# Optimization experiments

Measured on AMD Instinct MI355X. Metric: run time of the kernel, lower is better.

Reference implementation:

```python
"""Hybrid decoder trunk: interleaved HGRN2 gated linear recurrence and short gated convolution token mixers, each followed by a causal conv-GLU channel mixer.

Inputs: x (BATCH, SEQ, D_MODEL) float32 plus stacked per-layer parameters.
Output: (BATCH, SEQ, D_MODEL) final-RMSNorm'd residual stream.
Layer i uses token mixer (i mod 2): 0 = HGRN2, 1 = short gated conv. All mixers are causal.
"""
import jax, jax.numpy as jnp
from jax import lax

D_MODEL = 2048
BATCH = 2
SEQ = 4096
DEPTH = 2

N_MIXERS = 2
HGRN_EXPAND = 128
HGRN_HEADS = D_MODEL // HGRN_EXPAND
HGRN_F_DIM = HGRN_HEADS * HGRN_EXPAND
HGRN_I_DIM = D_MODEL
HGRN_HEAD_I = HGRN_I_DIM // HGRN_HEADS
CHUNK = 64
CONV_WIDTH = 3
D_FF = 5632
EPS = 1e-6
N_HGRN = (DEPTH + 1) // 2
N_SC = DEPTH // 2


def rms_norm(x, w):
    x32 = x.astype(jnp.float32)
    y = x32 * lax.rsqrt(jnp.mean(x32 * x32, axis=-1, keepdims=True) + EPS)
    return (y * w.astype(jnp.float32)).astype(x.dtype)


def causal_dwconv(u, w):
    """Depthwise causal conv over positions. u: (B, T, C), w: (K, C); y_t = sum_k w[k] * u_{t-K+1+k}."""
    K = w.shape[0]
    T = u.shape[1]
    up = jnp.pad(u, ((0, 0), (K - 1, 0), (0, 0)))
    return sum(up[:, k:k + T] * w[k] for k in range(K))


def chunked_gated_recurrence(q, k, v, logf):
    """S_t = diag(f_t) S_{t-1} + k_t v_t^T, o_t = S_t^T q_t, in chunkwise form.
    q, k, logf: (B, T, H, dk) float32; v: (B, T, H, dv). Returns (B, T, H*dv)."""
    B, T, H, dk = q.shape
    dv = v.shape[-1]
    n = T // CHUNK

    def to_chunks(a):
        return a.reshape(B, n, CHUNK, H, a.shape[-1]).transpose(1, 0, 3, 2, 4)

    causal = jnp.tril(jnp.ones((CHUNK, CHUNK), dtype=bool))

    def step(S, inp):
        qc, kc, vc, gc = inp
        b = jnp.cumsum(gc, axis=2)
        rel = b[:, :, :, None, :] - b[:, :, None, :, :]
        rel = jnp.where(causal[:, :, None], rel, -jnp.inf)
        A = jnp.einsum('bhtd,bhsd,bhtsd->bhts', qc, kc, jnp.exp(rel))
        o = jnp.einsum('bhts,bhsv->bhtv', A, vc) + jnp.einsum('bhtd,bhdv->bhtv', qc * jnp.exp(b), S)
        b_last = b[:, :, -1:, :]
        S = jnp.exp(b_last[:, :, 0, :])[..., None] * S + jnp.einsum(
            'bhsd,bhsv->bhdv', kc * jnp.exp(b_last - b), vc)
        return S, o

    S0 = jnp.zeros((B, H, dk, dv), jnp.float32)
    _, o = lax.scan(step, S0, (to_chunks(q), to_chunks(k), to_chunks(v), to_chunks(logf)))
    return o.transpose(1, 0, 3, 2, 4).reshape(B, T, H * dv)


def hgrn2_mixer(xn, w_in, lb, out_gain, w_out):
    """HGRN2 token mixer. xn: (B, T, D); lb: (F,) per-layer forget-gate lower bound."""
    B, T, _ = xn.shape
    proj = xn @ w_in
    q, fr, v, g = jnp.split(proj, [HGRN_F_DIM, 2 * HGRN_F_DIM, 2 * HGRN_F_DIM + HGRN_I_DIM], axis=-1)
    q = jax.nn.silu(q.astype(jnp.float32)) * (HGRN_EXPAND ** -0.5)
    f = lb + (1.0 - lb) * jax.nn.sigmoid(fr.astype(jnp.float32))
    k = 1.0 - f
    logf = jnp.log(f)

    def heads(a, d):
        return a.reshape(B, T, HGRN_HEADS, d).astype(jnp.float32)

    o = chunked_gated_recurrence(heads(q, HGRN_EXPAND), heads(k, HGRN_EXPAND),
                                 heads(v, HGRN_HEAD_I), heads(logf, HGRN_EXPAND))
    o = rms_norm(o, out_gain) * jax.nn.silu(g.astype(jnp.float32))
    return (o @ w_out.astype(jnp.float32)).astype(xn.dtype)


def short_conv_mixer(xn, w_in, conv_w, w_out):
    """y = W_out( B * conv3( C * h ) ), [B, C, h] = W_in x."""
    proj = xn @ w_in
    gb, gc, h = jnp.split(proj, 3, axis=-1)
    y = gb * causal_dwconv(gc * h, conv_w)
    return y @ w_out


def conv_glu_ffn(xn, w_up, conv_w, w_down):
    """Gated MLP with causal depthwise conv between up-projection and activation."""
    u = causal_dwconv(xn @ w_up, conv_w)
    gate, val = jnp.split(u, 2, axis=-1)
    return (jax.nn.silu(gate) * val) @ w_down


def setup_inputs(seed: int = 0) -> dict:
    key = jax.random.key(seed)
    ks = jax.random.split(key, 16)
    f32 = jnp.float32

    def w(k, shape, fan_in):
        return jax.random.normal(k, shape, f32) * (fan_in ** -0.5)

    def gain(k, shape):
        return 1.0 + 0.02 * jax.random.normal(k, shape, f32)

    return {
        "x": jax.random.normal(ks[0], (BATCH, SEQ, D_MODEL), f32),
        "norm_mix": gain(ks[1], (DEPTH, D_MODEL)),
        "norm_ffn": gain(ks[2], (DEPTH, D_MODEL)),
        "hgrn_w_in": w(ks[3], (N_HGRN, D_MODEL, 2 * HGRN_F_DIM + 2 * HGRN_I_DIM), D_MODEL),
        "hgrn_lb_table": 0.1 * jax.random.normal(ks[4], (DEPTH + 1, HGRN_F_DIM), f32),
        "hgrn_out_norm": gain(ks[5], (N_HGRN, HGRN_I_DIM)),
        "hgrn_w_out": w(ks[6], (N_HGRN, HGRN_I_DIM, D_MODEL), HGRN_I_DIM),
        "sc_w_in": w(ks[7], (N_SC, D_MODEL, 3 * D_MODEL), D_MODEL),
        "sc_conv": w(ks[8], (N_SC, CONV_WIDTH, D_MODEL), CONV_WIDTH),
        "sc_w_out": w(ks[9], (N_SC, D_MODEL, D_MODEL), D_MODEL),
        "ffn_w_up": w(ks[10], (DEPTH, D_MODEL, 2 * D_FF), D_MODEL),
        "ffn_conv": w(ks[11], (DEPTH, CONV_WIDTH, 2 * D_FF), CONV_WIDTH),
        "ffn_w_down": w(ks[12], (DEPTH, D_FF, D_MODEL), D_FF),
        "final_norm": gain(ks[13], (D_MODEL,)),
    }


def reference(x, norm_mix, norm_ffn, hgrn_w_in, hgrn_lb_table, hgrn_out_norm, hgrn_w_out,
              sc_w_in, sc_conv, sc_w_out, ffn_w_up, ffn_conv, ffn_w_down, final_norm):
    lb_all = jnp.cumsum(jax.nn.softmax(hgrn_lb_table.astype(jnp.float32), axis=0), axis=0)
    h = x
    for i in range(DEPTH):
        j = i // N_MIXERS
        xn = rms_norm(h, norm_mix[i])
        if i % N_MIXERS == 0:
            mix = hgrn2_mixer(xn, hgrn_w_in[j], lb_all[i], hgrn_out_norm[j], hgrn_w_out[j])
        else:
            mix = short_conv_mixer(xn, sc_w_in[j], sc_conv[j], sc_w_out[j])
        h = h + mix.astype(h.dtype)
        h = h + conv_glu_ffn(rms_norm(h, norm_ffn[i]), ffn_w_up[i], ffn_conv[i], ffn_w_down[i]).astype(h.dtype)
    return rms_norm(h, final_norm)
```

## Files before the change

### kernel.hip

```cpp
#include <hip/hip_runtime.h>
#include <hip/hip_cooperative_groups.h>
#include <cstdio>
#include <cstdint>
namespace cg = cooperative_groups;
#ifndef MK_SINGLE
#define MK_SINGLE 1
#endif
namespace pg8 {
#define PG8_LAS __attribute__((address_space(3)))
typedef unsigned short bf16_t;
typedef short bf16x8 __attribute__((ext_vector_type(8)));
typedef float f32x4 __attribute__((ext_vector_type(4)));
typedef unsigned u32x4 __attribute__((ext_vector_type(4)));
constexpr int BM = 256, BK = 64, HALF = 128, HTB = HALF * BK * 2  , STAGE_BYTES = 8 * HTB, NXCD = 8, WGM = 8;

__host__ __device__ __forceinline__ int lds_byte(int r, int c) { const int st = (r >> 4) * 2 + (c >> 5), rr = r & 15, cc = c & 31, ob = rr * 64 + cc * 2; return st * 1024 + (ob ^ (((ob >> 9) & 1) << 5)); }
__host__ __device__ __forceinline__ void stage_rc(int b, int& R, int& C) { const int st = b / 1024, sb = b % 1024, swz = sb ^ (((sb >> 9) & 1) << 5); R = (st >> 1) * 16 + swz / 64; C = (st & 1) * 32 + (swz % 64) / 2; }
__host__ __device__ __forceinline__ int perm32(int rho) { const int n = rho >> 4, i = rho & 15; return 8 * (i >> 2) + 4 * n + (i & 3); }

struct Unit { int pm, pn; };
struct Gemm { const bf16_t* A; const bf16_t* Bt; int M, N, K; };

struct StaticOrder {
    int nM, nN, nwg, G, c;
    __host__ __device__ void init(int M, int N, int G_, int c_) { nM = M / BM; nN = N / BM; nwg = nM * nN; G = G_; c = c_; }
    __host__ __device__ bool next(int i, Unit& u) const {
        const long L = (long)i * G + c; if (L >= nwg) return false;
        int wgid = (int)L; { const int q = nwg / NXCD, r = nwg % NXCD, xcd = wgid % NXCD, off = wgid / NXCD; wgid = (xcd < r ? xcd * (q + 1) : r * (q + 1) + (xcd - r) * q) + off; }
        const int nig = WGM * nN, gid = wgid / nig, fm = gid * WGM, gsz = (nM - fm) < WGM ? (nM - fm) : WGM;
        u.pm = fm + ((wgid % nig) % gsz); u.pn = (wgid % nig) / gsz; return true;
    }
    __device__ __forceinline__ void a_ready(const Unit&) const {}
    __device__ __forceinline__ void done(const Unit&) const {}
};
__device__ __forceinline__ unsigned cvt_pk_bf16(float lo, float hi) { unsigned r; asm volatile("v_cvt_pk_bf16_f32 %0, %1, %2" : "=v"(r) : "v"(lo), "v"(hi)); return r; }
template <int mode, int KC_> struct Epi {
    static constexpr bool PERM = true, AFTER_DRAIN = false; static constexpr int KC = KC_;
    bf16_t* O; int ldc;
    float* out; const float* res; const float* ss;
    bf16_t* Q; float* LOGF; bf16_t* V; bf16_t* G; const float* lbt;
    __device__ __forceinline__ void operator()(const f32x4 (&acc)[2][2][4][2], const Unit& u, int wr, int wc, int fr_, int fq_) const {
        int l_; asm volatile("v_mbcnt_lo_u32_b32 %0, -1, 0\n\tv_mbcnt_hi_u32_b32 %0, -1, %0" : "=v"(l_));
        const int fr = l_ & 15, fq = l_ >> 4; (void)fr_; (void)fq_;
        const int row0 = u.pm * BM + wr * 64 + fr;
        if constexpr (mode == 0) {
            const int col0 = u.pn * BM + wc * 32 + 8 * fq;
#pragma unroll
            for (int ai = 0; ai < 2; ++ai)
#pragma unroll
                for (int m = 0; m < 4; ++m) { bf16_t* rowp = O + (size_t)(row0 + ai * HALF + m * 16) * ldc + col0;
#pragma unroll
                    for (int bj = 0; bj < 2; ++bj) { const f32x4 v0 = acc[ai][bj][m][0], v1 = acc[ai][bj][m][1];
                        u32x4 w; w.x = cvt_pk_bf16(v0[0], v0[1]); w.y = cvt_pk_bf16(v0[2], v0[3]); w.z = cvt_pk_bf16(v1[0], v1[1]); w.w = cvt_pk_bf16(v1[2], v1[3]);
                        *(u32x4*)(rowp + bj * HALF) = w; } }
        } else if constexpr (mode == 1) {
            const int col0 = u.pn * BM + wc * 32 + 8 * fq;
#pragma unroll
            for (int ai = 0; ai < 2; ++ai)
#pragma unroll
                for (int m = 0; m < 4; ++m) { const int row = row0 + ai * HALF + m * 16; const size_t off = (size_t)row * 2048 + col0;
                    float sc = 1.0f;
                    if (ss) { const f32x4* sp = (const f32x4*)(ss + (size_t)row * 16); const f32x4 a = sp[0], b = sp[1], c = sp[2], d = sp[3];
                        const float t = ((a[0] + a[1]) + (a[2] + a[3])) + ((b[0] + b[1]) + (b[2] + b[3])) + ((c[0] + c[1]) + (c[2] + c[3])) + ((d[0] + d[1]) + (d[2] + d[3]));
                        sc = __builtin_amdgcn_rsqf(t * (1.0f / 2048.0f) + 1e-6f); }
#pragma unroll
                    for (int bj = 0; bj < 2; ++bj) { const f32x4 r0 = *(const f32x4*)(res + off + bj * HALF), r1 = *(const f32x4*)(res + off + bj * HALF + 4);
                        *(f32x4*)(out + off + bj * HALF) = r0 + acc[ai][bj][m][0] * sc; *(f32x4*)(out + off + bj * HALF + 4) = r1 + acc[ai][bj][m][1] * sc; }
                    asm volatile("" ::: "memory"); }
        } else {
            const int sec = u.pn >> 3, col0 = (u.pn & 7) * BM + wc * 32 + 8 * fq;
            if (sec == 2) {
#pragma unroll
                for (int ai = 0; ai < 2; ++ai)
#pragma unroll
                    for (int m = 0; m < 4; ++m) { bf16_t* rowp = V + (size_t)(row0 + ai * HALF + m * 16) * 2048 + col0;
#pragma unroll
                        for (int bj = 0; bj < 2; ++bj) { const f32x4 v0 = acc[ai][bj][m][0], v1 = acc[ai][bj][m][1];
                            u32x4 w; w.x = cvt_pk_bf16(v0[0], v0[1]); w.y = cvt_pk_bf16(v0[2], v0[3]); w.z = cvt_pk_bf16(v1[0], v1[1]); w.w = cvt_pk_bf16(v1[2], v1[3]);
                            *(u32x4*)(rowp + bj * HALF) = w; } }
            } else if (sec == 1) {
                f32x4 lb[2][2];
#pragma unroll
                for (int bj = 0; bj < 2; ++bj)
#pragma unroll
                    for (int n = 0; n < 2; ++n) { const float* p = lbt + col0 + bj * HALF + 4 * n; const f32x4 t0 = *(const f32x4*)p, t1 = *(const f32x4*)(p + 2048), t2 = *(const f32x4*)(p + 4096);
#pragma unroll
                        for (int j = 0; j < 4; ++j) { const float mx = fmaxf(t0[j], fmaxf(t1[j], t2[j])); const float e0 = __expf(t0[j] - mx), e1 = __expf(t1[j] - mx), e2 = __expf(t2[j] - mx); lb[bj][n][j] = e0 / (e0 + e1 + e2); } }
#pragma unroll
                for (int ai = 0; ai < 2; ++ai)
#pragma unroll
                    for (int m = 0; m < 4; ++m) { float* rowp = LOGF + (size_t)(row0 + ai * HALF + m * 16) * 2048 + col0;
#pragma unroll
                        for (int bj = 0; bj < 2; ++bj)
#pragma unroll
                            for (int n = 0; n < 2; ++n) { f32x4 o;
#pragma unroll
                                for (int j = 0; j < 4; ++j) { const float a = acc[ai][bj][m][n][j]; const float sg = __builtin_amdgcn_rcpf(1.0f + __expf(-a)); const float l = lb[bj][n][j]; o[j] = __logf(l + (1.0f - l) * sg); }
                                *(f32x4*)(rowp + bj * HALF + 4 * n) = o; } }
            } else {
                bf16_t* base = sec == 0 ? Q : G; const float sc = sec == 0 ? 0.08838834764831845f : 1.0f;
#pragma unroll
                for (int ai = 0; ai < 2; ++ai)
#pragma unroll
                    for (int m = 0; m < 4; ++m) { bf16_t* rowp = base + (size_t)(row0 + ai * HALF + m * 16) * 2048 + col0;
#pragma unroll
                        for (int bj = 0; bj < 2; ++bj) { f32x4 v0 = acc[ai][bj][m][0], v1 = acc[ai][bj][m][1];
#pragma unroll
                            for (int j = 0; j < 4; ++j) { v0[j] = v0[j] * sc * __builtin_amdgcn_rcpf(1.0f + __expf(-v0[j])); v1[j] = v1[j] * sc * __builtin_amdgcn_rcpf(1.0f + __expf(-v1[j])); }
                            u32x4 w; w.x = cvt_pk_bf16(v0[0], v0[1]); w.y = cvt_pk_bf16(v0[2], v0[3]); w.z = cvt_pk_bf16(v1[0], v1[1]); w.w = cvt_pk_bf16(v1[2], v1[3]);
                            *(u32x4*)(rowp + bj * HALF) = w; } }
            }
        }
    }
};

template <class Epi, class Sched, bool ALIGN_EPI = false, bool SP2 = false>
__device__ __forceinline__ void gemm_phase(PG8_LAS unsigned char* lds, const Gemm g, const Sched& S, const Epi& E, const int wid) {
    int lane_; asm volatile("v_mbcnt_lo_u32_b32 %0, -1, 0\n\tv_mbcnt_hi_u32_b32 %0, -1, %0" : "=v"(lane_));
    const int lane = lane_, tid = wid * 64 + lane, wr = wid >> 2, wc = wid & 3, fr = lane & 15, fq = lane >> 4;
    constexpr int K = Epi::KC, nt = K / BK;
    unsigned voffA[2], voffB[2];
#pragma unroll
    for (int i = 0; i < 2; ++i) { int R, C; stage_rc(tid * 16 + i * 8192, R, C); const int Rb = Epi::PERM ? ((R & ~31) + perm32(R & 31)) : R;
        voffA[i] = (unsigned)(R * K + C) * 2u; voffB[i] = (unsigned)(Rb * K + C) * 2u; }
    const size_t kstep = (size_t)(BK * 2);
    const size_t hstep = (size_t)HALF * K * 2;
    const size_t tstep = 2 * hstep;
    const unsigned ldsw = (unsigned)wid * 1024u;
    const int aoff = lds_byte(wr * 64 + fr, fq * 8), boff = lds_byte(wc * 32 + fr, fq * 8);
#define PG8_SA(b, h) (((b) * 2 + (h)) * HTB)
#define PG8_SB(b, h) ((4 + (b) * 2 + (h)) * HTB)
#define PG8_STAGE(bufoff, gbase, voff) do { _Pragma("unroll") for (int _i = 0; _i < 2; ++_i) \
        __builtin_amdgcn_global_load_lds((const unsigned*)((const char*)(gbase) + (voff)[_i]), (PG8_LAS unsigned*)(lds + (bufoff) + ldsw + _i * 8192), 16, 0, 0); } while (0)
#define PG8_LDA(dst, b, h) do { _Pragma("unroll") for (int m = 0; m < 4; ++m) _Pragma("unroll") for (int k = 0; k < 2; ++k) dst[m][k] = *(const PG8_LAS bf16x8*)(lds + PG8_SA(b, h) + aoff + m * 2048 + k * 1024); } while (0)
#define PG8_LDB(dst, b, h) do { _Pragma("unroll") for (int n = 0; n < 2; ++n) _Pragma("unroll") for (int k = 0; k < 2; ++k) dst[n][k] = *(const PG8_LAS bf16x8*)(lds + PG8_SB(b, h) + boff + n * 2048 + k * 1024); } while (0)
#define PG8_MMA(ai, bj, At, Bt) do { __builtin_amdgcn_s_setprio(1); _Pragma("unroll") for (int m = 0; m < 4; ++m) _Pragma("unroll") for (int n = 0; n < 2; ++n) _Pragma("unroll") for (int k = 0; k < 2; ++k) \
        acc[ai][bj][m][n] = __builtin_amdgcn_mfma_f32_16x16x32_bf16(Bt[n][k], At[m][k], acc[ai][bj][m][n], 0, 0, 0); __builtin_amdgcn_s_setprio(0); } while (0)
#define PG8_WAIT_V(n) asm volatile("s_waitcnt vmcnt(" #n ")" ::: "memory")
#define PG8_WAIT_L(n) asm volatile("s_waitcnt lgkmcnt(" #n ")" ::: "memory")
#define PG8_BAR __builtin_amdgcn_s_barrier()
#define PG8_SCHED __builtin_amdgcn_sched_barrier(0)
    Unit cur, nxt; int ui = 0;
    if (!S.next(0, cur)) return;
    f32x4 acc[2][2][4][2];
#pragma unroll
    for (int a = 0; a < 2; ++a)
#pragma unroll
        for (int b = 0; b < 2; ++b)
#pragma unroll
            for (int m = 0; m < 4; ++m)
#pragma unroll
                for (int n = 0; n < 2; ++n) acc[a][b][m][n] = (f32x4){0.f, 0.f, 0.f, 0.f};
    bf16x8 At[4][2], B0[2][2], B1[2][2];
    const char* cA = (const char*)g.A + (size_t)cur.pm * tstep; const char* cB = (const char*)g.Bt + (size_t)cur.pn * tstep;
    S.a_ready(cur);
    if constexpr (SP2) {
        PG8_STAGE(PG8_SB(0, 0), cB, voffB); PG8_STAGE(PG8_SB(0, 1), cB + hstep, voffB); PG8_STAGE(PG8_SA(0, 0), cA, voffA); PG8_STAGE(PG8_SA(0, 1), cA + hstep, voffA);
        if (wr == 1) PG8_BAR;
        PG8_WAIT_V(2); PG8_BAR;
        PG8_STAGE(PG8_SB(1, 0), cB + kstep, voffB); PG8_STAGE(PG8_SA(1, 0), cA + kstep, voffA); PG8_STAGE(PG8_SB(1, 1), cB + hstep + kstep, voffB);
        PG8_WAIT_V(6); PG8_BAR;
    } else {
        PG8_STAGE(PG8_SB(0, 0), cB, voffB); PG8_STAGE(PG8_SA(0, 0), cA, voffA); PG8_STAGE(PG8_SB(0, 1), cB + hstep, voffB); PG8_STAGE(PG8_SA(0, 1), cA + hstep, voffA);
        if (wr == 1) PG8_BAR;
        PG8_WAIT_V(4); PG8_BAR;
        PG8_STAGE(PG8_SB(1, 0), cB + kstep, voffB); PG8_STAGE(PG8_SA(1, 0), cA + kstep, voffA); PG8_STAGE(PG8_SB(1, 1), cB + hstep + kstep, voffB);
        PG8_WAIT_V(6); PG8_BAR;
    }
    for (;;) {
        const bool has_next = S.next(ui + 1, nxt);
        const char* nA = has_next ? (const char*)g.A + (size_t)nxt.pm * tstep : cA; const char* nB = has_next ? (const char*)g.Bt + (size_t)nxt.pn * tstep : cB;
        for (int t = 0; t < nt; t += 2) {
            const bool last = (t == nt - 2);
            const char* a1 = cA + (size_t)(t + 1) * kstep;
            const char* a2 = last ? nA : cA + (size_t)(t + 2) * kstep; const char* b2 = last ? nB : cB + (size_t)(t + 2) * kstep;
            const char* a3 = a2 + kstep; const char* b3 = b2 + kstep;
            if (last && has_next) S.a_ready(nxt);
            if constexpr (SP2) {
            PG8_LDB(B0, 0, 0); PG8_LDB(B1, 0, 1); PG8_SCHED; PG8_LDA(At, 0, 0); PG8_STAGE(PG8_SA(1, 1), a1 + hstep, voffA);
            PG8_WAIT_V(8); PG8_WAIT_L(0); PG8_BAR; PG8_MMA(0, 0, At, B0); PG8_MMA(0, 1, At, B1); PG8_BAR; PG8_SCHED;
            PG8_LDA(At, 0, 1); PG8_STAGE(PG8_SB(0, 0), b2, voffB); PG8_STAGE(PG8_SB(0, 1), b2 + hstep, voffB); PG8_STAGE(PG8_SA(0, 0), a2, voffA);
            PG8_WAIT_V(8); PG8_WAIT_L(0); PG8_BAR; PG8_MMA(1, 0, At, B0); PG8_MMA(1, 1, At, B1); PG8_BAR; PG8_SCHED;
            PG8_LDB(B0, 1, 0); PG8_LDB(B1, 1, 1); PG8_SCHED; PG8_LDA(At, 1, 0); PG8_STAGE(PG8_SA(0, 1), a2 + hstep, voffA);
            PG8_WAIT_V(8); PG8_WAIT_L(0); PG8_BAR; PG8_MMA(0, 0, At, B0); PG8_MMA(0, 1, At, B1); PG8_BAR; PG8_SCHED;
            PG8_LDA(At, 1, 1); PG8_STAGE(PG8_SB(1, 0), b3, voffB); PG8_STAGE(PG8_SB(1, 1), b3 + hstep, voffB); PG8_STAGE(PG8_SA(1, 0), a3, voffA);
            PG8_WAIT_V(8); PG8_WAIT_L(0); PG8_BAR; PG8_MMA(1, 0, At, B0); PG8_MMA(1, 1, At, B1); PG8_BAR; PG8_SCHED;
            } else {
            PG8_LDB(B0, 0, 0); PG8_SCHED; PG8_LDA(At, 0, 0); PG8_STAGE(PG8_SA(1, 1), a1 + hstep, voffA);
            PG8_WAIT_L(8); PG8_BAR; PG8_WAIT_L(0); PG8_MMA(0, 0, At, B0); PG8_BAR; PG8_SCHED;
            PG8_LDB(B1, 0, 1); PG8_STAGE(PG8_SB(0, 0), b2, voffB);
            PG8_BAR; PG8_WAIT_L(0); PG8_MMA(0, 1, At, B1); PG8_BAR;
            PG8_LDA(At, 0, 1); PG8_STAGE(PG8_SA(0, 0), a2, voffA);
            PG8_BAR; PG8_WAIT_L(0); PG8_MMA(1, 0, At, B0); PG8_BAR; PG8_SCHED;
            PG8_STAGE(PG8_SB(0, 1), b2 + hstep, voffB);
            PG8_WAIT_V(6); PG8_BAR; PG8_MMA(1, 1, At, B1); PG8_BAR;
            PG8_LDB(B0, 1, 0); PG8_SCHED; PG8_LDA(At, 1, 0); PG8_STAGE(PG8_SA(0, 1), a2 + hstep, voffA);
            PG8_WAIT_L(8); PG8_BAR; PG8_WAIT_L(0); PG8_MMA(0, 0, At, B0); PG8_BAR; PG8_SCHED;
            PG8_LDB(B1, 1, 1); PG8_STAGE(PG8_SB(1, 0), b3, voffB);
            PG8_BAR; PG8_WAIT_L(0); PG8_MMA(0, 1, At, B1); PG8_BAR;
            PG8_LDA(At, 1, 1); PG8_STAGE(PG8_SA(1, 0), a3, voffA);
            PG8_BAR; PG8_WAIT_L(0); PG8_MMA(1, 0, At, B0); PG8_BAR; PG8_SCHED;
            PG8_STAGE(PG8_SB(1, 1), b3 + hstep, voffB);
            PG8_WAIT_V(6); PG8_BAR; PG8_MMA(1, 1, At, B1); PG8_BAR;
            }
        }
        if constexpr (ALIGN_EPI) { if (wr == 0) PG8_BAR; }
        if constexpr (!Epi::AFTER_DRAIN) { E(acc, cur, wr, wc, fr, fq); S.done(cur); }
        if (!has_next) break;
#pragma unroll
        for (int a = 0; a < 2; ++a)
#pragma unroll
            for (int b = 0; b < 2; ++b)
#pragma unroll
                for (int m = 0; m < 4; ++m)
#pragma unroll
                    for (int n = 0; n < 2; ++n) acc[a][b][m][n] = (f32x4){0.f, 0.f, 0.f, 0.f};
        cur = nxt; cA = nA; cB = nB; ++ui;
        if constexpr (ALIGN_EPI) { if (wr == 1) PG8_BAR; }
    }
    PG8_WAIT_V(0);
    if constexpr (!ALIGN_EPI) { if (wr == 0) PG8_BAR; }
    PG8_BAR;
    if constexpr (Epi::AFTER_DRAIN) { E.fused(acc, cur, wr, wc, fr, fq, lds, wid, lane); S.done(cur); }
#undef PG8_SA
#undef PG8_SB
#undef PG8_STAGE
#undef PG8_LDA
#undef PG8_LDB
#undef PG8_MMA
#undef PG8_WAIT_V
#undef PG8_WAIT_L
#undef PG8_BAR
#undef PG8_SCHED
}
}

#define LAS __attribute__((address_space(3)))
typedef unsigned short bf16;
typedef short bf16x8 __attribute__((ext_vector_type(8)));
typedef float f32x4 __attribute__((ext_vector_type(4)));
typedef unsigned u32x4 __attribute__((ext_vector_type(4)));
typedef unsigned u32x2 __attribute__((ext_vector_type(2)));
constexpr int NWAVES = 8, NTHR = 512;
constexpr int SEQ = 4096, D = 2048, M = 8192, HD = 128, FF = 5632, NIN = 8192, NSC = 6144, NUP = 11264;
constexpr int NTASK = 2048;
constexpr float EPS = 1e-6f;
constexpr int LDS_BYTES = 147456;

constexpr size_t MiB = 1u << 20;
constexpr size_t WS_WIN = 1 * MiB, WS_WOH = WS_WIN + 32 * MiB, WS_WUP0 = WS_WOH + 8 * MiB, WS_WUP1 = WS_WUP0 + 44 * MiB, WS_WDN0 = WS_WUP1 + 44 * MiB, WS_WDN1 = WS_WDN0 + 22 * MiB,
                 WS_WSI = WS_WDN1 + 22 * MiB, WS_WSO = WS_WSI + 24 * MiB, WS_XN = WS_WSO + 8 * MiB, WS_R = WS_XN + 32 * MiB;
constexpr size_t WS_Q = WS_R, WS_LOGF = WS_Q + 32 * MiB  , WS_V = WS_LOGF + 64 * MiB  , WS_G = WS_V + 32 * MiB, WS_UT = WS_G + 32 * MiB, WS_SP = WS_UT + 128 * MiB,
                 WS_DEC = WS_SP + 64 * MiB, WS_SS = WS_DEC + 1 * MiB, WS_R_END = WS_SS + 1 * MiB;
constexpr size_t WS_U = WS_R, WS_ACT = WS_U + 176 * MiB;
constexpr size_t WS_P2 = WS_R, WS_Y = WS_P2 + 96 * MiB;
constexpr size_t WS_END = WS_R_END;
static_assert(WS_ACT + 88 * MiB <= WS_END && WS_Y + 32 * MiB <= WS_END, "ws map");

__device__ __forceinline__ unsigned pk_bf16(float lo, float hi) { return pg8::cvt_pk_bf16(lo, hi); }
__device__ __forceinline__ float bf_lo(unsigned w) { return __uint_as_float(w << 16); }
__device__ __forceinline__ float bf_hi(unsigned w) { return __uint_as_float(w & 0xffff0000u); }
__device__ __forceinline__ float bf1(bf16 h) { return __uint_as_float(((unsigned)h) << 16); }
__device__ __forceinline__ float wave_sum(float v) {
#pragma unroll
    for (int o = 1; o < 64; o <<= 1) v += __shfl_xor(v, o);
    return v;
}
__device__ __forceinline__ int lane_id() { int l; asm volatile("v_mbcnt_lo_u32_b32 %0, -1, 0\n\tv_mbcnt_hi_u32_b32 %0, -1, %0" : "=v"(l)); return l; }
__device__ __forceinline__ float silu_f(float a) { return a * __builtin_amdgcn_rcpf(1.0f + __expf(-a)); }

__device__ __forceinline__ void p0_transpose_item(const float* W, int K, int N, bf16* WT, LAS float* scr, int item, int lane) {
    const int nblk = N / 32, kb = item / nblk, nb = item % nblk, k0 = 64 * kb, n0 = 32 * nb;
#pragma unroll 8
    for (int i = 0; i < 32; ++i) { const int kk = 2 * i + (lane >> 5); scr[kk * 33 + (lane & 31)] = W[(size_t)(k0 + kk) * N + n0 + (lane & 31)]; }
    asm volatile("s_waitcnt lgkmcnt(0)" ::: "memory");
    const int c = lane & 7;
#pragma unroll
    for (int j = 0; j < 4; ++j) { const int n = (lane >> 3) + 8 * j; const LAS float* s = scr + (8 * c) * 33 + n;
        u32x4 o; o.x = pk_bf16(s[0 * 33], s[1 * 33]); o.y = pk_bf16(s[2 * 33], s[3 * 33]); o.z = pk_bf16(s[4 * 33], s[5 * 33]); o.w = pk_bf16(s[6 * 33], s[7 * 33]);
        *(u32x4*)(WT + (size_t)(n0 + n) * K + k0 + 8 * c) = o; }
    asm volatile("s_waitcnt lgkmcnt(0)" ::: "memory");
}

__device__ __forceinline__ void rms_row_bf16(const float* xrow, const float* w, bf16* orow, int lane) {
    const f32x4* xr = (const f32x4*)xrow + lane; const f32x4* wr = (const f32x4*)w + lane;
    f32x4 v[8]; float s = 0.f;
#pragma unroll
    for (int j = 0; j < 8; ++j) { v[j] = xr[64 * j]; s += (v[j][0] * v[j][0] + v[j][1] * v[j][1]) + (v[j][2] * v[j][2] + v[j][3] * v[j][3]); }
    const float rstd = __builtin_amdgcn_rsqf(wave_sum(s) * (1.0f / D) + EPS);
    u32x2* o8 = (u32x2*)orow + lane;
#pragma unroll
    for (int j = 0; j < 8; ++j) { const f32x4 g = wr[64 * j]; u32x2 o; o.x = pk_bf16(v[j][0] * rstd * g[0], v[j][1] * rstd * g[1]); o.y = pk_bf16(v[j][2] * rstd * g[2], v[j][3] * rstd * g[3]); o8[64 * j] = o; }
}
__device__ __forceinline__ void rms_row_f32(const float* xrow, const float* w, float* orow, int lane) {
    const f32x4* xr = (const f32x4*)xrow + lane; const f32x4* wr = (const f32x4*)w + lane;
    f32x4 v[8]; float s = 0.f;
#pragma unroll
    for (int j = 0; j < 8; ++j) { v[j] = xr[64 * j]; s += (v[j][0] * v[j][0] + v[j][1] * v[j][1]) + (v[j][2] * v[j][2] + v[j][3] * v[j][3]); }
    const float rstd = __builtin_amdgcn_rsqf(wave_sum(s) * (1.0f / D) + EPS);
    f32x4* o = (f32x4*)orow + lane;
#pragma unroll
    for (int j = 0; j < 8; ++j) { const f32x4 g = wr[64 * j]; o[64 * j] = v[j] * rstd * g; }
}

__device__ __forceinline__ void unpack8(const u32x4 w, float (&f)[8]) { f[0] = bf_lo(w.x); f[1] = bf_hi(w.x); f[2] = bf_lo(w.y); f[3] = bf_hi(w.y); f[4] = bf_lo(w.z); f[5] = bf_hi(w.z); f[6] = bf_lo(w.w); f[7] = bf_hi(w.w); }
__device__ __forceinline__ void load8f(const float* p, float (&f)[8]) { const f32x4 a = *(const f32x4*)p, b = *(const f32x4*)(p + 4); f[0] = a[0]; f[1] = a[1]; f[2] = a[2]; f[3] = a[3]; f[4] = b[0]; f[5] = b[1]; f[6] = b[2]; f[7] = b[3]; }
__device__ __forceinline__ void conv_glu_phase(const bf16* U, const float* cw  , bf16* ACT, int gtid, int gthreads) {
    constexpr int NCG = FF / 8, RS = 16, NSEG = M / RS;
    for (int it = gtid; it < NCG * NSEG; it += gthreads) {
        const int jg = it % NCG, seg = it / NCG, c0 = jg * 8, t0 = seg * RS;
        float wg[3][8], wv[3][8];
#pragma unroll
        for (int k = 0; k < 3; ++k) { load8f(cw + k * NUP + c0, wg[k]); load8f(cw + k * NUP + FF + c0, wv[k]); }
        float g2[8], g1[8], v2[8], v1[8];
        if ((t0 & (SEQ - 1)) == 0) {
#pragma unroll
            for (int j = 0; j < 8; ++j) { g2[j] = 0.f; g1[j] = 0.f; v2[j] = 0.f; v1[j] = 0.f; }
        } else {
            unpack8(*(const u32x4*)(U + (size_t)(t0 - 2) * NUP + c0), g2); unpack8(*(const u32x4*)(U + (size_t)(t0 - 1) * NUP + c0), g1);
            unpack8(*(const u32x4*)(U + (size_t)(t0 - 2) * NUP + FF + c0), v2); unpack8(*(const u32x4*)(U + (size_t)(t0 - 1) * NUP + FF + c0), v1);
        }
#pragma unroll 4
        for (int r = 0; r < RS; ++r) {
            float g0[8], v0[8];
            unpack8(*(const u32x4*)(U + (size_t)(t0 + r) * NUP + c0), g0); unpack8(*(const u32x4*)(U + (size_t)(t0 + r) * NUP + FF + c0), v0);
            float o[8];
#pragma unroll
            for (int j = 0; j < 8; ++j) { const float cgv = wg[0][j] * g2[j] + wg[1][j] * g1[j] + wg[2][j] * g0[j]; const float cvv = wv[0][j] * v2[j] + wv[1][j] * v1[j] + wv[2][j] * v0[j];
                o[j] = silu_f(cgv) * cvv; g2[j] = g1[j]; g1[j] = g0[j]; v2[j] = v1[j]; v1[j] = v0[j]; }
            u32x4 w; w.x = pk_bf16(o[0], o[1]); w.y = pk_bf16(o[2], o[3]); w.z = pk_bf16(o[4], o[5]); w.w = pk_bf16(o[6], o[7]);
            *(u32x4*)(ACT + (size_t)(t0 + r) * FF + c0) = w;
        }
    }
}
__device__ __forceinline__ void short_conv_phase(const bf16* P2, const float* cw  , bf16* Y, int gtid, int gthreads) {
    constexpr int NCG = D / 8, RS = 16, NSEG = M / RS;
    for (int it = gtid; it < NCG * NSEG; it += gthreads) {
        const int jg = it % NCG, seg = it / NCG, c0 = jg * 8, t0 = seg * RS;
        float w3[3][8];
#pragma unroll
        for (int k = 0; k < 3; ++k) load8f(cw + k * D + c0, w3[k]);
        float z2[8], z1[8];
        if ((t0 & (SEQ - 1)) == 0) {
#pragma unroll
            for (int j = 0; j < 8; ++j) { z2[j] = 0.f; z1[j] = 0.f; }
        } else {
            float a[8], b[8];
            unpack8(*(const u32x4*)(P2 + (size_t)(t0 - 2) * NSC + D + c0), a); unpack8(*(const u32x4*)(P2 + (size_t)(t0 - 2) * NSC + 2 * D + c0), b);
#pragma unroll
            for (int j = 0; j < 8; ++j) z2[j] = a[j] * b[j];
            unpack8(*(const u32x4*)(P2 + (size_t)(t0 - 1) * NSC + D + c0), a); unpack8(*(const u32x4*)(P2 + (size_t)(t0 - 1) * NSC + 2 * D + c0), b);
#pragma unroll
            for (int j = 0; j < 8; ++j) z1[j] = a[j] * b[j];
        }
#pragma unroll 4
        for (int r = 0; r < RS; ++r) {
            float gb[8], a[8], b[8], o[8];
            const bf16* rp = P2 + (size_t)(t0 + r) * NSC + c0;
            unpack8(*(const u32x4*)rp, gb); unpack8(*(const u32x4*)(rp + D), a); unpack8(*(const u32x4*)(rp + 2 * D), b);
#pragma unroll
            for (int j = 0; j < 8; ++j) { const float z0 = a[j] * b[j]; o[j] = gb[j] * (w3[0][j] * z2[j] + w3[1][j] * z1[j] + w3[2][j] * z0); z2[j] = z1[j]; z1[j] = z0; }
            u32x4 w; w.x = pk_bf16(o[0], o[1]); w.y = pk_bf16(o[2], o[3]); w.z = pk_bf16(o[4], o[5]); w.w = pk_bf16(o[6], o[7]);
            *(u32x4*)(Y + (size_t)(t0 + r) * D + c0) = w;
        }
    }
}

__device__ __forceinline__ f32x4 mma_t(const bf16x8 a, const bf16x8 b, const f32x4 c) { return __builtin_amdgcn_mfma_f32_16x16x32_bf16(b, a, c, 0, 0, 0); }
constexpr int QE_LD = 136, KT_LD = 72;
constexpr int R1_QE = 0, R1_KE = R1_QE + 64 * QE_LD * 2, R1_KDT = R1_KE + 64 * QE_LD * 2, R1_VT = R1_KDT + 128 * KT_LD * 2, R1_AM = R1_VT + 128 * KT_LD * 2, R1_TOT = R1_AM + 64 * KT_LD * 2, R1_END = R1_TOT + 4 * 128 * 4;
static_assert(R1_END <= 131072, "R1 LDS");

__device__ __forceinline__ void r1_phase(unsigned char* lds, bf16* Q, const float* LOGF, const bf16* V, float* OINTRA, float* UT, float* DEC, int nblk, int blk, const int wid, const int lane) {
    const int tid = wid * 64 + lane, fr = lane & 15, fq = lane >> 4;
    bf16* sQE = (bf16*)(lds + R1_QE); bf16* sKE = (bf16*)(lds + R1_KE); bf16* sKDT = (bf16*)(lds + R1_KDT); bf16* sVT = (bf16*)(lds + R1_VT); bf16* sAM = (bf16*)(lds + R1_AM); float* sTOT = (float*)(lds + R1_TOT);
    const int seg = tid >> 7, d = tid & 127;
    for (int task = blk; task < NTASK; task += nblk) {
        const int bh = task >> 6, c = task & 63, b_ = bh >> 4, h = bh & 15, m0 = b_ * SEQ + c * 64;
        const size_t gbase = (size_t)(m0 + seg * 16) * D + h * HD + d;
        float lf[16], cs[16];
#pragma unroll
        for (int i = 0; i < 16; ++i) lf[i] = LOGF[gbase + (size_t)i * D];
        float run = 0.f;
#pragma unroll
        for (int i = 0; i < 16; ++i) { run += lf[i]; cs[i] = run; }
        sTOT[seg * 128 + d] = run;
        __syncthreads();
        const float t0 = sTOT[d], t1 = sTOT[128 + d], t2 = sTOT[256 + d], t3 = sTOT[384 + d];
        const float off = (seg > 0 ? t0 : 0.f) + (seg > 1 ? t1 : 0.f) + (seg > 2 ? t2 : 0.f);
        const float rref = t0 + t1, blast = (t0 + t1) + (t2 + t3);
        unsigned kdp[8], vtp[8];
#pragma unroll
        for (int i = 0; i < 16; i += 2) {
            float kd2[2]; unsigned short vraw[2];
#pragma unroll
            for (int e = 0; e < 2; ++e) { const int ii = i + e; const float bb = cs[ii] + off; const float qv = bf1(Q[gbase + (size_t)ii * D]); const float kk = 1.0f - __expf(lf[ii]);
                const float qe = qv * __expf(bb - rref), ke = kk * __expf(rref - bb); kd2[e] = kk * __expf(blast - bb);
                const int t = seg * 16 + ii;
                sQE[t * QE_LD + d] = (bf16)(pk_bf16(qe, 0.f) & 0xffffu); sKE[t * QE_LD + d] = (bf16)(pk_bf16(ke, 0.f) & 0xffffu);
                Q[gbase + (size_t)ii * D] = (bf16)(pk_bf16(qv * __expf(bb), 0.f) & 0xffffu);
                vraw[e] = V[gbase + (size_t)ii * D]; }
            kdp[i >> 1] = pk_bf16(kd2[0], kd2[1]); vtp[i >> 1] = (unsigned)vraw[0] | ((unsigned)vraw[1] << 16);
        }
        { u32x4 w0, w1; w0.x = kdp[0]; w0.y = kdp[1]; w0.z = kdp[2]; w0.w = kdp[3]; w1.x = kdp[4]; w1.y = kdp[5]; w1.z = kdp[6]; w1.w = kdp[7];
          *(u32x4*)(sKDT + d * KT_LD + seg * 16) = w0; *(u32x4*)(sKDT + d * KT_LD + seg * 16 + 8) = w1;
          w0.x = vtp[0]; w0.y = vtp[1]; w0.z = vtp[2]; w0.w = vtp[3]; w1.x = vtp[4]; w1.y = vtp[5]; w1.z = vtp[6]; w1.w = vtp[7];
          *(u32x4*)(sVT + d * KT_LD + seg * 16) = w0; *(u32x4*)(sVT + d * KT_LD + seg * 16 + 8) = w1; }
        if (seg == 0) DEC[(size_t)task * 128 + d] = __expf(blast);
        __syncthreads();
#pragma unroll
        for (int q = 0; q < 2; ++q) { const int id = wid * 2 + q, ti = id >> 2, sj = id & 3; f32x4 acc = {0.f, 0.f, 0.f, 0.f};
            if (sj <= ti) {
#pragma unroll
                for (int kk = 0; kk < 4; ++kk) { const bf16x8 a = *(const bf16x8*)(sQE + (ti * 16 + fr) * QE_LD + kk * 32 + fq * 8), b = *(const bf16x8*)(sKE + (sj * 16 + fr) * QE_LD + kk * 32 + fq * 8); acc = mma_t(a, b, acc); }
                const int t = ti * 16 + fr, s0 = sj * 16 + 4 * fq;
#pragma unroll
                for (int j = 0; j < 4; ++j) if (s0 + j > t) acc[j] = 0.f;
            }
            u32x2 w; w.x = pk_bf16(acc[0], acc[1]); w.y = pk_bf16(acc[2], acc[3]);
            *(u32x2*)(sAM + (ti * 16 + fr) * KT_LD + sj * 16 + 4 * fq) = w; }
        { const bf16x8 a0 = *(const bf16x8*)(sVT + (wid * 16 + fr) * KT_LD + fq * 8), a1 = *(const bf16x8*)(sVT + (wid * 16 + fr) * KT_LD + 32 + fq * 8);
          float* up = UT + (size_t)task * 16384 + (size_t)(wid * 16 + fr) * 128 + 4 * fq;
#pragma unroll
          for (int dj = 0; dj < 8; ++dj) { const bf16x8 b0 = *(const bf16x8*)(sKDT + (dj * 16 + fr) * KT_LD + fq * 8), b1 = *(const bf16x8*)(sKDT + (dj * 16 + fr) * KT_LD + 32 + fq * 8);
              f32x4 acc = {0.f, 0.f, 0.f, 0.f}; acc = mma_t(a0, b0, acc); acc = mma_t(a1, b1, acc); *(f32x4*)(up + dj * 16) = acc; } }
        __syncthreads();
        { const int ti = wid >> 1; const bf16x8 a0 = *(const bf16x8*)(sAM + (ti * 16 + fr) * KT_LD + fq * 8), a1 = *(const bf16x8*)(sAM + (ti * 16 + fr) * KT_LD + 32 + fq * 8);
          float* op = OINTRA + (size_t)(m0 + ti * 16 + fr) * D + h * HD + 4 * fq;
#pragma unroll
          for (int q = 0; q < 4; ++q) { const int vj = (wid & 1) * 4 + q; const bf16x8 b0 = *(const bf16x8*)(sVT + (vj * 16 + fr) * KT_LD + fq * 8), b1 = *(const bf16x8*)(sVT + (vj * 16 + fr) * KT_LD + 32 + fq * 8);
              f32x4 acc = {0.f, 0.f, 0.f, 0.f}; acc = mma_t(a0, b0, acc); acc = mma_t(a1, b1, acc); *(f32x4*)(op + vj * 16) = acc; } }
        __syncthreads();
    }
}
__device__ __forceinline__ void r2_phase(const float* UT, const float* DEC, bf16* SP, int gtid, int gthreads) {
    for (int e = gtid; e < 32 * 4096; e += gthreads) {
        const int bh = e >> 12, rem = e & 4095, d4 = (rem & 31) * 4;
        f32x4 S = {0.f, 0.f, 0.f, 0.f};
#pragma unroll 8
        for (int c = 0; c < 64; ++c) { const size_t task = (size_t)bh * 64 + c;
            u32x2 w; w.x = pk_bf16(S[0], S[1]); w.y = pk_bf16(S[2], S[3]); *(u32x2*)(SP + task * 16384 + (size_t)rem * 4) = w;
            const f32x4 u = *(const f32x4*)(UT + task * 16384 + (size_t)rem * 4), dc = *(const f32x4*)(DEC + task * 128 + d4);
            S = dc * S + u; }
    }
}
__device__ __forceinline__ void r3_phase(const bf16* QE2, const bf16* SP, const float* OINTRA, const bf16* G, const float* gain, bf16* OG, float* SS, int gw, int ngw, int lane) {
    const int fr = lane & 15, fq = lane >> 4;
    for (int un = gw; un < NTASK * 4; un += ngw) {
        const int task = un >> 2, ti = un & 3, bh = task >> 6, c = task & 63, b_ = bh >> 4, h = bh & 15, row = b_ * SEQ + c * 64 + ti * 16 + fr;
        const bf16* ap = QE2 + (size_t)row * D + h * HD + fq * 8; bf16x8 a[4];
#pragma unroll
        for (int kk = 0; kk < 4; ++kk) a[kk] = *(const bf16x8*)(ap + kk * 32);
        const bf16* sp = SP + (size_t)task * 16384 + (size_t)fr * 128 + fq * 8; const size_t obase = (size_t)row * D + h * HD + 4 * fq;
        float ssum = 0.f;
#pragma unroll
        for (int vj = 0; vj < 8; ++vj) { f32x4 acc = *(const f32x4*)(OINTRA + obase + vj * 16);
#pragma unroll
            for (int kk = 0; kk < 4; ++kk) { const bf16x8 b = *(const bf16x8*)(sp + (size_t)vj * 16 * 128 + kk * 32); acc = mma_t(a[kk], b, acc); }
            ssum += (acc[0] * acc[0] + acc[1] * acc[1]) + (acc[2] * acc[2] + acc[3] * acc[3]);
            const f32x4 gn = *(const f32x4*)(gain + h * HD + vj * 16 + 4 * fq); const u32x2 gw2 = *(const u32x2*)(G + obase + vj * 16);
            u32x2 w; w.x = pk_bf16(acc[0] * gn[0] * bf_lo(gw2.x), acc[1] * gn[1] * bf_hi(gw2.x)); w.y = pk_bf16(acc[2] * gn[2] * bf_lo(gw2.y), acc[3] * gn[3] * bf_hi(gw2.y));
            *(u32x2*)(OG + obase + vj * 16) = w; }
        ssum += __shfl_xor(ssum, 16); ssum += __shfl_xor(ssum, 32);
        if (fq == 0) SS[(size_t)row * 16 + h] = ssum;
    }
}

#define XB_TMO      128
#define XB_XCNT(j)  (256  + 64 * (j))
#define XB_XSUB(j)  (1280 + 64 * (j))
#define XB_XGEN(j)  (2304 + 64 * (j))
#define XB_TOP      3328
#define XB_TOPGEN   3392
#define XCD_BAR_WORDS 3456
#define XB_SPIN_CAP (1u << 20)
__device__ __forceinline__ unsigned xb_ld(unsigned* p)              { return __hip_atomic_load(p, __ATOMIC_RELAXED, __HIP_MEMORY_SCOPE_AGENT); }
__device__ __forceinline__ unsigned xb_add(unsigned* p, unsigned v) { return __hip_atomic_fetch_add(p, v, __ATOMIC_RELAXED, __HIP_MEMORY_SCOPE_AGENT); }
__device__ __forceinline__ unsigned xb_xcc_id() { return (unsigned)__builtin_amdgcn_s_getreg((3 << 11) | 20) & 0xFu; }
#define XB_SPIN(cond, bar) do { unsigned _sp = 0; while (cond) { __builtin_amdgcn_s_sleep(1); \
    if ((++_sp & 255u) == 0u) { if (xb_ld(&(bar)[XB_TMO])) break; if (_sp > XB_SPIN_CAP) { atomicAdd(&(bar)[XB_TMO], 1u); break; } } } } while (0)
__device__ __forceinline__ void xcd_barrier_complete(unsigned* bar, unsigned x, unsigned G, unsigned& nloc, unsigned& nx) {
    unsigned sum, cnt, mine, sp = 0u;
    for (;;) {
        sum = 0u; cnt = 0u; mine = 0u;
#pragma unroll
        for (unsigned j = 0; j < 16; ++j) { const unsigned c = xb_ld(&bar[XB_XCNT(j)]); sum += c; cnt += (c > 0u) ? 1u : 0u; mine = (j == x) ? c : mine; }
        if (sum == G) break;
        __builtin_amdgcn_s_sleep(1);
        if ((++sp & 255u) == 0u) { if (xb_ld(&bar[XB_TMO])) break; if (sp > XB_SPIN_CAP) { atomicAdd(&bar[XB_TMO], 1u); break; } }
    }
    nloc = mine > 0u ? mine : 1u; nx = cnt > 0u ? cnt : 1u;
}
__device__ __forceinline__ void xcd_barrier(unsigned* bar, volatile LAS unsigned* st, int wave, unsigned G) {
    asm volatile("s_waitcnt vmcnt(0)" ::: "memory");
    __syncthreads();
    if (wave == 0 && lane_id() == 0) {
        const unsigned x = xb_xcc_id();
        __builtin_amdgcn_s_waitcnt(0);
        unsigned nloc = st[0], nx = st[1];
        if (nloc == 0u) { xcd_barrier_complete(bar, x, G, nloc, nx); st[0] = nloc; st[1] = nx; }
        const unsigned old = xb_add(&bar[XB_XSUB(x)], 1u);
        const unsigned gen = old / nloc;
        if (old + 1u == (gen + 1u) * nloc) {
            __builtin_amdgcn_fence(__ATOMIC_RELEASE, "agent");
            asm volatile("s_waitcnt vmcnt(0)" ::: "memory");
            const unsigned og = xb_add(&bar[XB_TOP], 1u);
            const unsigned tg = og / nx;
            if (og + 1u == (tg + 1u) * nx) xb_add(&bar[XB_TOPGEN], 1u);
            else XB_SPIN(xb_ld(&bar[XB_TOPGEN]) == tg, bar);
            __builtin_amdgcn_fence(__ATOMIC_ACQUIRE, "agent");
            xb_add(&bar[XB_XGEN(x)], 1u);
            asm volatile("s_waitcnt vmcnt(0)" ::: "memory");
        } else {
            XB_SPIN(xb_ld(&bar[XB_XGEN(x)]) == gen, bar);
            __builtin_amdgcn_fence(__ATOMIC_ACQUIRE, "agent");
            asm volatile("s_waitcnt vmcnt(0)" ::: "memory");
        }
    }
    __syncthreads();
}

enum { PH_P0 = 0, PH_G1, PH_R1, PH_R2, PH_R3, PH_G2, PH_N1, PH_G3, PH_C1, PH_G4, PH_N2, PH_G5, PH_C2, PH_G6, PH_N3, PH_G7, PH_C3, PH_G8, PH_FN, NPH };
struct Args { const float* in[14]; float* out; unsigned char* ws; int ph_lo, ph_hi; };

__global__ void __launch_bounds__(NTHR, 2) trunk_fwd(Args args) {
    extern __shared__ __attribute__((aligned(16))) unsigned char lds[];
    const int wave = __builtin_amdgcn_readfirstlane(threadIdx.x >> 6);
    const int G_ = gridDim.x, blk = blockIdx.x, ngw = G_ * NWAVES, gthreads = G_ * NTHR;
#define LANE_SETUP() int lane = lane_id(); asm volatile("" : "+v"(lane)); const int tid = wave * 64 + lane, gw = blk * NWAVES + wave, gtid = blk * NTHR + tid; (void)tid; (void)gw; (void)gtid
    unsigned char* ws = args.ws;
    float* H = args.out;
    bf16* XN = (bf16*)(ws + WS_XN);
    const int lo = args.ph_lo, hi = args.ph_hi;
#define IN(k) (lo <= (k) && (k) < hi)
    if (lo < 0) cg::this_grid().sync();
    volatile LAS unsigned* bst = (volatile LAS unsigned*)((LAS unsigned char*)lds + 131072 + 1024);
    unsigned* bar = (unsigned*)ws;
    if (hi - lo > 1) {
        if (wave == 0) { const int l0 = lane_id(); if (l0 < 2) bst[l0] = 0u; if (l0 == 0) (void)xb_add(&bar[XB_XCNT(xb_xcc_id())], 1u); }
        __syncthreads();
    }
#define SEAM(k) do { if ((k) + 1 < hi) xcd_barrier(bar, bst, wave, (unsigned)G_); } while (0)
#define RUN_GEMM(MODE, KC, Aptr, Bptr, NN, SETUP) do { pg8::Gemm g{(const bf16*)(Aptr), (const bf16*)(Bptr), M, (NN), (KC)}; pg8::Epi<MODE, KC> E{}; SETUP; \
        pg8::StaticOrder S; S.init(M, (NN), G_, blk); pg8::gemm_phase<pg8::Epi<MODE, KC>, pg8::StaticOrder, true, true>((LAS unsigned char*)lds, g, S, E, wave); } while (0)
    if (IN(PH_P0)) { LANE_SETUP();
        LAS float* scr = (LAS float*)((LAS unsigned char*)lds + wave * 16384);
        constexpr int I_IN = (D / 64) * (NIN / 32), I_OH = (D / 64) * (D / 32), I_UP = (D / 64) * (NUP / 32), I_DN = (FF / 64) * (D / 32), I_SI = (D / 64) * (NSC / 32), I_SO = I_OH;
        constexpr int NITEMS = I_IN + I_OH + 2 * I_UP + 2 * I_DN + I_SI + I_SO;
        for (int it = gw; it < NITEMS; it += ngw) {
            int r = it;
            if (r < I_IN) { p0_transpose_item(args.in[3], D, NIN, (bf16*)(ws + WS_WIN), scr, r, lane); continue; } r -= I_IN;
            if (r < I_OH) { p0_transpose_item(args.in[6], D, D, (bf16*)(ws + WS_WOH), scr, r, lane); continue; } r -= I_OH;
            if (r < I_UP) { p0_transpose_item(args.in[10], D, NUP, (bf16*)(ws + WS_WUP0), scr, r, lane); continue; } r -= I_UP;
            if (r < I_DN) { p0_transpose_item(args.in[12], FF, D, (bf16*)(ws + WS_WDN0), scr, r, lane); continue; } r -= I_DN;
            if (r < I_SI) { p0_transpose_item(args.in[7], D, NSC, (bf16*)(ws + WS_WSI), scr, r, lane); continue; } r -= I_SI;
            if (r < I_SO) { p0_transpose_item(args.in[9], D, D, (bf16*)(ws + WS_WSO), scr, r, lane); continue; } r -= I_SO;
            if (r < I_UP) { p0_transpose_item(args.in[10] + (size_t)D * NUP, D, NUP, (bf16*)(ws + WS_WUP1), scr, r, lane); continue; } r -= I_UP;
            p0_transpose_item(args.in[12] + (size_t)FF * D, FF, D, (bf16*)(ws + WS_WDN1), scr, r, lane);
        }
        for (int m = gw; m < M; m += ngw) rms_row_bf16(args.in[0] + (size_t)m * D, args.in[1], XN + (size_t)m * D, lane);
        SEAM(PH_P0);
    }
    if (IN(PH_G1)) {
        RUN_GEMM(2, 2048, XN, ws + WS_WIN, NIN, (E.Q = (bf16*)(ws + WS_Q), E.LOGF = (float*)(ws + WS_LOGF), E.V = (bf16*)(ws + WS_V), E.G = (bf16*)(ws + WS_G), E.lbt = args.in[4]));
        SEAM(PH_G1);
    }
    if (IN(PH_R1)) { LANE_SETUP();
#ifndef NO_R1
        r1_phase(lds, (bf16*)(ws + WS_Q), (const float*)(ws + WS_LOGF), (const bf16*)(ws + WS_V), (float*)(ws + WS_LOGF), (float*)(ws + WS_UT), (float*)(ws + WS_DEC), G_, blk, wave, lane);
#endif
        SEAM(PH_R1);
    }
    if (IN(PH_R2)) { LANE_SETUP();
#ifndef NO_R2
        r2_phase((const float*)(ws + WS_UT), (const float*)(ws + WS_DEC), (bf16*)(ws + WS_SP), gtid, gthreads);
#endif
        SEAM(PH_R2);
    }
    if (IN(PH_R3)) { LANE_SETUP();
#ifndef NO_R3
        r3_phase((const bf16*)(ws + WS_Q), (const bf16*)(ws + WS_SP), (const float*)(ws + WS_LOGF), (const bf16*)(ws + WS_G), args.in[5], (bf16*)(ws + WS_V), (float*)(ws + WS_SS), gw, ngw, lane);
#endif
        SEAM(PH_R3);
    }
    if (IN(PH_G2)) {
        RUN_GEMM(1, 2048, ws + WS_V, ws + WS_WOH, D, (E.out = H, E.res = args.in[0], E.ss = (const float*)(ws + WS_SS)));
        SEAM(PH_G2);
    }
    if (IN(PH_N1)) { LANE_SETUP(); for (int m = gw; m < M; m += ngw) rms_row_bf16(H + (size_t)m * D, args.in[2], XN + (size_t)m * D, lane); SEAM(PH_N1); }
    if (IN(PH_G3)) { RUN_GEMM(0, 2048, XN, ws + WS_WUP0, NUP, (E.O = (bf16*)(ws + WS_U), E.ldc = NUP)); SEAM(PH_G3); }
    if (IN(PH_C1)) { LANE_SETUP();
#ifndef NO_CONV
        conv_glu_phase((const bf16*)(ws + WS_U), args.in[11], (bf16*)(ws + WS_ACT), gtid, gthreads);
#endif
        SEAM(PH_C1);
    }
    if (IN(PH_G4)) { RUN_GEMM(1, 5632, ws + WS_ACT, ws + WS_WDN0, D, (E.out = H, E.res = H, E.ss = nullptr)); SEAM(PH_G4); }
    if (IN(PH_N2)) { LANE_SETUP(); for (int m = gw; m < M; m += ngw) rms_row_bf16(H + (size_t)m * D, args.in[1] + D, XN + (size_t)m * D, lane); SEAM(PH_N2); }
    if (IN(PH_G5)) { RUN_GEMM(0, 2048, XN, ws + WS_WSI, NSC, (E.O = (bf16*)(ws + WS_P2), E.ldc = NSC)); SEAM(PH_G5); }
    if (IN(PH_C2)) { LANE_SETUP();
#ifndef NO_CONV
        short_conv_phase((const bf16*)(ws + WS_P2), args.in[8], (bf16*)(ws + WS_Y), gtid, gthreads);
#endif
        SEAM(PH_C2);
    }
    if (IN(PH_G6)) { RUN_GEMM(1, 2048, ws + WS_Y, ws + WS_WSO, D, (E.out = H, E.res = H, E.ss = nullptr)); SEAM(PH_G6); }
    if (IN(PH_N3)) { LANE_SETUP(); for (int m = gw; m < M; m += ngw) rms_row_bf16(H + (size_t)m * D, args.in[2] + D, XN + (size_t)m * D, lane); SEAM(PH_N3); }
    if (IN(PH_G7)) { RUN_GEMM(0, 2048, XN, ws + WS_WUP1, NUP, (E.O = (bf16*)(ws + WS_U), E.ldc = NUP)); SEAM(PH_G7); }
    if (IN(PH_C3)) { LANE_SETUP();
#ifndef NO_CONV
        conv_glu_phase((const bf16*)(ws + WS_U), args.in[11] + 3 * NUP, (bf16*)(ws + WS_ACT), gtid, gthreads);
#endif
        SEAM(PH_C3);
    }
    if (IN(PH_G8)) { RUN_GEMM(1, 5632, ws + WS_ACT, ws + WS_WDN1, D, (E.out = H, E.res = H, E.ss = nullptr)); SEAM(PH_G8); }
    if (IN(PH_FN)) { LANE_SETUP(); for (int m = gw; m < M; m += ngw) rms_row_f32(H + (size_t)m * D, args.in[13], H + (size_t)m * D, lane); }
#undef IN
#undef LANE_SETUP
#undef SEAM
#undef RUN_GEMM
}

extern "C" void kernel_launch(void* const* d_in, const int* in_sizes, int n_in, void* d_out, int out_size, void* d_ws, size_t ws_size, hipStream_t stream) {
    static int grid = 0;
    if (grid == 0) {
        if (n_in != 14 || in_sizes[0] != M * D || out_size != M * D || ws_size < WS_END) { fprintf(stderr, "kernel_launch: unexpected shapes (n_in %d, in0 %d, out %d, ws %zu < %zu)\n", n_in, n_in > 0 ? in_sizes[0] : -1, out_size, ws_size, (size_t)WS_END); grid = -1; return; }
        int dev = 0, cus = 0, per_cu = 0;
        if (hipGetDevice(&dev) != hipSuccess || hipDeviceGetAttribute(&cus, hipDeviceAttributeMultiprocessorCount, dev) != hipSuccess) { grid = -1; return; }
        if (hipFuncSetAttribute((const void*)trunk_fwd, hipFuncAttributeMaxDynamicSharedMemorySize, LDS_BYTES) != hipSuccess) { fprintf(stderr, "kernel_launch: hipFuncSetAttribute failed\n"); grid = -1; return; }
        if (hipOccupancyMaxActiveBlocksPerMultiprocessor(&per_cu, (const void*)trunk_fwd, NTHR, LDS_BYTES) != hipSuccess || per_cu < 1) { fprintf(stderr, "kernel_launch: occupancy query says %d\n", per_cu); per_cu = 1; }
        (void)hipGetLastError();
        grid = cus * 1;
    }
    if (grid < 0) return;
    if (hipMemsetAsync(d_ws, 0, 16384, stream) != hipSuccess) { fprintf(stderr, "kernel_launch: memset failed\n"); return; }
    Args a{};
    for (int i = 0; i < 14; ++i) a.in[i] = (const float*)d_in[i];
    a.out = (float*)d_out; a.ws = (unsigned char*)d_ws;
#if MK_SINGLE
    a.ph_lo = 0; a.ph_hi = NPH;
    void* kargs[] = {&a};
    hipError_t e = hipLaunchCooperativeKernel((const void*)trunk_fwd, dim3(grid), dim3(NTHR), kargs, LDS_BYTES, stream);
    if (e != hipSuccess) fprintf(stderr, "kernel_launch: cooperative launch failed: %s (grid %d)\n", hipGetErrorString(e), grid);
#else
    for (int p = 0; p < NPH; ++p) { a.ph_lo = p; a.ph_hi = p + 1; hipLaunchKernelGGL(trunk_fwd, dim3(grid), dim3(NTHR), LDS_BYTES, stream, a); }
#endif
}
```

Measured before the change: 2.253 ms.

## Fuse RMSNorm, conv-GLU and gate math into GEMM epilogues across the trunk

Restructures the persistent trunk kernel. RMSNorm sum-of-squares is now accumulated by atomics in the residual GEMM epilogues, and norm scales are applied in the following GEMM epilogues instead of in separate norm passes. The FFN causal conv-GLU is computed in the up-projection epilogue using DPP lane shifts, and HGRN q/k/decay preprocessing moves into the input GEMM epilogue. The residual stream is kept in bf16, and weight conversion is partly overlapped with idle blocks. This removes several full-tensor passes and grid barriers, at the cost of bf16 residual precision, atomic ordering nondeterminism and much more complex epilogues.

```diff
diff --git a/kernel.hip b/kernel.hip
--- a/kernel.hip
+++ b/kernel.hip
@@ -34,39 +34,187 @@
     __device__ __forceinline__ void done(const Unit&) const {}
 };
 __device__ __forceinline__ unsigned cvt_pk_bf16(float lo, float hi) { unsigned r; asm volatile("v_cvt_pk_bf16_f32 %0, %1, %2" : "=v"(r) : "v"(lo), "v"(hi)); return r; }
+typedef float f32x2 __attribute__((ext_vector_type(2)));
+typedef unsigned u32x2 __attribute__((ext_vector_type(2)));
+__device__ __forceinline__ float ror1(float v) { return __int_as_float(__builtin_amdgcn_update_dpp(0, __float_as_int(v), 0x121, 0xf, 0xf, true)); }
+__device__ __forceinline__ float ror2(float v) { return __int_as_float(__builtin_amdgcn_update_dpp(0, __float_as_int(v), 0x122, 0xf, 0xf, true)); }
+template <int K_> __device__ __forceinline__ float shr_dpp(float v) { return __int_as_float(__builtin_amdgcn_update_dpp(0, __float_as_int(v), 0x110 + K_, 0xf, 0xf, true)); }
+__device__ __forceinline__ float bc15_dpp(float v) { return __int_as_float(__builtin_amdgcn_update_dpp(0, __float_as_int(v), 0x15F, 0xf, 0xf, false)); }
+template <int K_> __device__ __forceinline__ float shr_keep(float old, float v) { return __int_as_float(__builtin_amdgcn_update_dpp(__float_as_int(old), __float_as_int(v), 0x110 + K_, 0xf, 0xf, false)); }
 template <int mode, int KC_> struct Epi {
     static constexpr bool PERM = true, AFTER_DRAIN = false; static constexpr int KC = KC_;
-    bf16_t* O; int ldc;
+    bf16_t* O; int ldc; const float* ssp_in;
+    bf16_t* Ub; const float* cw;
+    bf16_t* hb; float* ssp_out;
+    const bf16_t* resb;
     float* out; const float* res; const float* ss;
     bf16_t* Q; float* LOGF; bf16_t* V; bf16_t* G; const float* lbt;
+    bf16_t* KE;
     __device__ __forceinline__ void operator()(const f32x4 (&acc)[2][2][4][2], const Unit& u, int wr, int wc, int fr_, int fq_) const {
         int l_; asm volatile("v_mbcnt_lo_u32_b32 %0, -1, 0\n\tv_mbcnt_hi_u32_b32 %0, -1, %0" : "=v"(l_));
         const int fr = l_ & 15, fq = l_ >> 4; (void)fr_; (void)fq_;
         const int row0 = u.pm * BM + wr * 64 + fr;
         if constexpr (mode == 0) {
             const int col0 = u.pn * BM + wc * 32 + 8 * fq;
+            float rs[2][4];
 #pragma unroll
             for (int ai = 0; ai < 2; ++ai)
 #pragma unroll
-                for (int m = 0; m < 4; ++m) { bf16_t* rowp = O + (size_t)(row0 + ai * HALF + m * 16) * ldc + col0;
-#pragma unroll
-                    for (int bj = 0; bj < 2; ++bj) { const f32x4 v0 = acc[ai][bj][m][0], v1 = acc[ai][bj][m][1];
+                for (int m = 0; m < 4; ++m) rs[ai][m] = ssp_in ? ssp_in[row0 + ai * HALF + m * 16] : 1.0f;
+            if (ssp_in) {
+#pragma unroll
+                for (int ai = 0; ai < 2; ++ai)
+#pragma unroll
+                    for (int m = 0; m < 4; ++m) rs[ai][m] = __builtin_amdgcn_rsqf(rs[ai][m] * (1.0f / 2048.0f) + 1e-6f); }
+#pragma unroll
+            for (int ai = 0; ai < 2; ++ai)
+#pragma unroll
+                for (int m = 0; m < 4; ++m) { const int row = row0 + ai * HALF + m * 16; bf16_t* rowp = O + (size_t)row * ldc + col0;
+#pragma unroll
+                    for (int bj = 0; bj < 2; ++bj) { const f32x4 v0 = acc[ai][bj][m][0] * rs[ai][m], v1 = acc[ai][bj][m][1] * rs[ai][m];
                         u32x4 w; w.x = cvt_pk_bf16(v0[0], v0[1]); w.y = cvt_pk_bf16(v0[2], v0[3]); w.z = cvt_pk_bf16(v1[0], v1[1]); w.w = cvt_pk_bf16(v1[2], v1[3]);
                         *(u32x4*)(rowp + bj * HALF) = w; } }
         } else if constexpr (mode == 1) {
             const int col0 = u.pn * BM + wc * 32 + 8 * fq;
+            float sc8[2][4];
 #pragma unroll
             for (int ai = 0; ai < 2; ++ai)
 #pragma unroll
+                for (int m = 0; m < 4; ++m) sc8[ai][m] = ss ? ss[row0 + ai * HALF + m * 16] : 1.0f;
+            if (ss) {
+#pragma unroll
+                for (int ai = 0; ai < 2; ++ai)
+#pragma unroll
+                    for (int m = 0; m < 4; ++m) sc8[ai][m] = __builtin_amdgcn_rsqf(sc8[ai][m] * (1.0f / 2048.0f) + 1e-6f); }
+#pragma unroll
+            for (int ai = 0; ai < 2; ++ai)
+#pragma unroll
                 for (int m = 0; m < 4; ++m) { const int row = row0 + ai * HALF + m * 16; const size_t off = (size_t)row * 2048 + col0;
-                    float sc = 1.0f;
-                    if (ss) { const f32x4* sp = (const f32x4*)(ss + (size_t)row * 16); const f32x4 a = sp[0], b = sp[1], c = sp[2], d = sp[3];
-                        const float t = ((a[0] + a[1]) + (a[2] + a[3])) + ((b[0] + b[1]) + (b[2] + b[3])) + ((c[0] + c[1]) + (c[2] + c[3])) + ((d[0] + d[1]) + (d[2] + d[3]));
-                        sc = __builtin_amdgcn_rsqf(t * (1.0f / 2048.0f) + 1e-6f); }
-#pragma unroll
-                    for (int bj = 0; bj < 2; ++bj) { const f32x4 r0 = *(const f32x4*)(res + off + bj * HALF), r1 = *(const f32x4*)(res + off + bj * HALF + 4);
-                        *(f32x4*)(out + off + bj * HALF) = r0 + acc[ai][bj][m][0] * sc; *(f32x4*)(out + off + bj * HALF + 4) = r1 + acc[ai][bj][m][1] * sc; }
+                    const float sc = sc8[ai][m];
+                    float ssq = 0.f;
+#pragma unroll
+                    for (int bj = 0; bj < 2; ++bj) { f32x4 r0, r1;
+                        if (resb) { const u32x4 rw = *(const u32x4*)(resb + off + bj * HALF);
+                            r0 = (f32x4){__uint_as_float(rw.x << 16), __uint_as_float(rw.x & 0xffff0000u), __uint_as_float(rw.y << 16), __uint_as_float(rw.y & 0xffff0000u)};
+                            r1 = (f32x4){__uint_as_float(rw.z << 16), __uint_as_float(rw.z & 0xffff0000u), __uint_as_float(rw.w << 16), __uint_as_float(rw.w & 0xffff0000u)}; }
+                        else { r0 = *(const f32x4*)(res + off + bj * HALF); r1 = *(const f32x4*)(res + off + bj * HALF + 4); }
+                        const f32x4 o0 = r0 + acc[ai][bj][m][0] * sc, o1 = r1 + acc[ai][bj][m][1] * sc;
+                        if (out) { *(f32x4*)(out + off + bj * HALF) = o0; *(f32x4*)(out + off + bj * HALF + 4) = o1; }
+                        ssq += ((o0[0] * o0[0] + o0[1] * o0[1]) + (o0[2] * o0[2] + o0[3] * o0[3])) + ((o1[0] * o1[0] + o1[1] * o1[1]) + (o1[2] * o1[2] + o1[3] * o1[3]));
+                        if (hb) { u32x4 w; w.x = cvt_pk_bf16(o0[0], o0[1]); w.y = cvt_pk_bf16(o0[2], o0[3]); w.z = cvt_pk_bf16(o1[0], o1[1]); w.w = cvt_pk_bf16(o1[2], o1[3]); *(u32x4*)(hb + off + bj * HALF) = w; } }
+                    if (ssp_out) { ssq += __shfl_xor(ssq, 16); ssq += __shfl_xor(ssq, 32); if (fq == 0) unsafeAtomicAdd(ssp_out + row, ssq); }
                     asm volatile("" ::: "memory"); }
+        } else if constexpr (mode == 3) {
+            const int cbase = u.pn * 128 + wc * 32 + 8 * fq;
+            f32x4 WG[2][3], WV[2][3]; float rsa[2][4];
+#pragma unroll
+            for (int n = 0; n < 2; ++n)
+#pragma unroll
+                for (int k = 0; k < 3; ++k) { WG[n][k] = *(const f32x4*)(cw + k * 11264 + cbase + 4 * n); WV[n][k] = *(const f32x4*)(cw + k * 11264 + 5632 + cbase + 4 * n); }
+#pragma unroll
+            for (int ai = 0; ai < 2; ++ai)
+#pragma unroll
+                for (int m = 0; m < 4; ++m) rsa[ai][m] = ssp_in[row0 + ai * HALF + m * 16];
+#pragma unroll
+            for (int ai = 0; ai < 2; ++ai) {
+                float rs[4];
+#pragma unroll
+                for (int m = 0; m < 4; ++m) rs[m] = __builtin_amdgcn_rsqf(rsa[ai][m] * (1.0f / 2048.0f) + 1e-6f);
+                unsigned op[2][4][2];
+#pragma unroll
+                for (int n = 0; n < 2; ++n) {
+                    const f32x4 wg0 = WG[n][0], wg1 = WG[n][1], wg2 = WG[n][2], wv0 = WV[n][0], wv1 = WV[n][1], wv2 = WV[n][2];
+#pragma unroll
+                    for (int jp = 0; jp < 2; ++jp) {
+                        const f32x2 g0 = {wg0[2 * jp], wg0[2 * jp + 1]}, g1 = {wg1[2 * jp], wg1[2 * jp + 1]}, g2 = {wg2[2 * jp], wg2[2 * jp + 1]};
+                        const f32x2 h0 = {wv0[2 * jp], wv0[2 * jp + 1]}, h1 = {wv1[2 * jp], wv1[2 * jp + 1]}, h2 = {wv2[2 * jp], wv2[2 * jp + 1]};
+                        f32x2 cg[4], cv[4];
+                        { f32x2 x[4];
+#pragma unroll
+                          for (int m = 0; m < 4; ++m) x[m] = (f32x2){acc[ai][0][m][n][2 * jp], acc[ai][0][m][n][2 * jp + 1]} * rs[m];
+                          f32x2 q1 = {0.f, 0.f}, q2 = {0.f, 0.f};
+#pragma unroll
+                          for (int m = 0; m < 4; ++m) { f32x2 x1, x2; x1.x = shr_keep<1>(q1.x, x[m].x); x1.y = shr_keep<1>(q1.y, x[m].y); x2.x = shr_keep<2>(q2.x, x[m].x); x2.y = shr_keep<2>(q2.y, x[m].y);
+                              cg[m] = g0 * x2 + g1 * x1 + g2 * x[m]; if (m < 3) { q1.x = ror1(x[m].x); q1.y = ror1(x[m].y); q2.x = ror2(x[m].x); q2.y = ror2(x[m].y); } } }
+                        { f32x2 y[4];
+#pragma unroll
+                          for (int m = 0; m < 4; ++m) y[m] = (f32x2){acc[ai][1][m][n][2 * jp], acc[ai][1][m][n][2 * jp + 1]} * rs[m];
+                          f32x2 q1 = {0.f, 0.f}, q2 = {0.f, 0.f};
+#pragma unroll
+                          for (int m = 0; m < 4; ++m) { f32x2 y1, y2; y1.x = shr_keep<1>(q1.x, y[m].x); y1.y = shr_keep<1>(q1.y, y[m].y); y2.x = shr_keep<2>(q2.x, y[m].x); y2.y = shr_keep<2>(q2.y, y[m].y);
+                              cv[m] = h0 * y2 + h1 * y1 + h2 * y[m]; if (m < 3) { q1.x = ror1(y[m].x); q1.y = ror1(y[m].y); q2.x = ror2(y[m].x); q2.y = ror2(y[m].y); } } }
+#pragma unroll
+                        for (int m = 0; m < 4; ++m) { f32x2 sg; sg.x = __builtin_amdgcn_rcpf(1.0f + __expf(-cg[m].x)); sg.y = __builtin_amdgcn_rcpf(1.0f + __expf(-cg[m].y));
+                            const f32x2 o = cg[m] * sg * cv[m]; op[n][m][jp] = cvt_pk_bf16(o.x, o.y); }
+                        __builtin_amdgcn_sched_barrier(0);
+                    }
+                }
+#pragma unroll
+                for (int m = 0; m < 4; ++m) { const size_t row = (size_t)(row0 + ai * HALF + m * 16);
+                    if (m > 0 || fr >= 2) { u32x4 w; w.x = op[0][m][0]; w.y = op[0][m][1]; w.z = op[1][m][0]; w.w = op[1][m][1]; *(u32x4*)(O + row * 5632 + cbase) = w; }
+                    if ((m == 0 && fr < 2) || (m == 3 && fr >= 14)) { const f32x4 xg0 = acc[ai][0][m][0] * rs[m], xg1 = acc[ai][0][m][1] * rs[m], yv0 = acc[ai][1][m][0] * rs[m], yv1 = acc[ai][1][m][1] * rs[m];
+                        u32x4 w; w.x = cvt_pk_bf16(xg0[0], xg0[1]); w.y = cvt_pk_bf16(xg0[2], xg0[3]); w.z = cvt_pk_bf16(xg1[0], xg1[1]); w.w = cvt_pk_bf16(xg1[2], xg1[3]); *(u32x4*)(Ub + row * 11264 + cbase) = w;
+                        w.x = cvt_pk_bf16(yv0[0], yv0[1]); w.y = cvt_pk_bf16(yv0[2], yv0[3]); w.z = cvt_pk_bf16(yv1[0], yv1[1]); w.w = cvt_pk_bf16(yv1[2], yv1[3]); *(u32x4*)(Ub + row * 11264 + 5632 + cbase) = w; } }
+                __builtin_amdgcn_sched_barrier(0);
+            }
+        } else if constexpr (mode == 4) {
+            if (u.pn & 4) {
+                const int t = 16 + (u.pn >> 3) * 4 + (u.pn & 3); const bool isv = t < 24; bf16_t* base = isv ? V : G; const int col0 = ((t - 16) & 7) * BM + wc * 32 + 8 * fq;
+#pragma unroll
+                for (int ai = 0; ai < 2; ++ai)
+#pragma unroll
+                    for (int m = 0; m < 4; ++m) { bf16_t* rowp = base + (size_t)(row0 + ai * HALF + m * 16) * 2048 + col0;
+#pragma unroll
+                        for (int bj = 0; bj < 2; ++bj) { f32x4 v0 = acc[ai][bj][m][0], v1 = acc[ai][bj][m][1];
+                            if (!isv) {
+#pragma unroll
+                                for (int j = 0; j < 4; ++j) { v0[j] = v0[j] * __builtin_amdgcn_rcpf(1.0f + __expf(-v0[j])); v1[j] = v1[j] * __builtin_amdgcn_rcpf(1.0f + __expf(-v1[j])); } }
+                            u32x4 w; w.x = cvt_pk_bf16(v0[0], v0[1]); w.y = cvt_pk_bf16(v0[2], v0[3]); w.z = cvt_pk_bf16(v1[0], v1[1]); w.w = cvt_pk_bf16(v1[2], v1[3]);
+                            *(u32x4*)(rowp + bj * HALF) = w; } }
+            } else {
+                const int h = (u.pn >> 3) * 4 + (u.pn & 3), cl = wc * 32 + 8 * fq;
+                f32x4 lb[2];
+#pragma unroll
+                for (int n = 0; n < 2; ++n) { const float* p = lbt + h * 128 + cl + 4 * n; const f32x4 t0 = *(const f32x4*)p, t1 = *(const f32x4*)(p + 2048), t2 = *(const f32x4*)(p + 4096);
+#pragma unroll
+                    for (int j = 0; j < 4; ++j) { const float mx = fmaxf(t0[j], fmaxf(t1[j], t2[j])); const float e0 = __expf(t0[j] - mx), e1 = __expf(t1[j] - mx), e2 = __expf(t2[j] - mx); lb[n][j] = e0 / (e0 + e1 + e2); } }
+#pragma unroll
+                for (int ai = 0; ai < 2; ++ai) {
+                    const int m0 = u.pm * BM + ai * HALF + wr * 64;
+                    const int task = ((m0 >> 12) * 16 + h) * 64 + ((m0 & 4095) >> 6);
+                    unsigned qp[2][4][2], kp[2][4][2];
+#pragma unroll
+                    for (int n = 0; n < 2; ++n) {
+                        f32x4 er, ebr, dec;
+#pragma unroll
+                        for (int jp = 0; jp < 2; ++jp) {
+                            float qo[4][2], ko[4][2];
+#pragma unroll
+                            for (int e = 0; e < 2; ++e) { const int j = jp * 2 + e; const float l = lb[n][j];
+                                float kk[4], bb[4];
+#pragma unroll
+                                for (int m = 0; m < 4; ++m) { const float a = acc[ai][1][m][n][j]; const float sg = __builtin_amdgcn_rcpf(1.0f + __expf(-a)); const float f = l + (1.0f - l) * sg; kk[m] = 1.0f - f;
+                                    float s = __builtin_amdgcn_logf(f) * 0.6931471805599453f;     s += shr_dpp<1>(s); s += shr_dpp<2>(s); s += shr_dpp<4>(s); s += shr_dpp<8>(s); bb[m] = s; }
+                                const float t0 = bc15_dpp(bb[0]), t1 = bc15_dpp(bb[1]), t2 = bc15_dpp(bb[2]), t3 = bc15_dpp(bb[3]);
+                                const float c1 = t0 + t1; bb[1] += t0; bb[2] += c1; bb[3] += c1 + t2; const float bl = (c1 + t2) + t3;
+                                const float r = c1;
+#pragma unroll
+                                for (int m = 0; m < 4; ++m) { const float aq = acc[ai][0][m][n][j]; const float qv = aq * __builtin_amdgcn_rcpf(1.0f + __expf(-aq)) * 0.08838834764831845f; const float e1 = __expf(bb[m] - r);
+                                    qo[m][e] = qv * e1; ko[m][e] = kk[m] * __builtin_amdgcn_rcpf(e1); }
+                                er[j] = __expf(r); ebr[j] = __expf(bl - r); dec[j] = __expf(bl);
+                            }
+#pragma unroll
+                            for (int m = 0; m < 4; ++m) { qp[n][m][jp] = cvt_pk_bf16(qo[m][0], qo[m][1]); kp[n][m][jp] = cvt_pk_bf16(ko[m][0], ko[m][1]); }
+                        }
+                        if (fr == 0) { float* vp = LOGF + (size_t)task * 128 + cl + 4 * n; *(f32x4*)vp = er; *(f32x4*)(vp + 2048 * 128) = ebr; *(f32x4*)(vp + 2 * 2048 * 128) = dec; }
+                        __builtin_amdgcn_sched_barrier(0);
+                    }
+#pragma unroll
+                    for (int m = 0; m < 4; ++m) { const size_t off = (size_t)(row0 + ai * HALF + m * 16) * 2048 + h * 128 + cl;
+                        u32x4 w; w.x = qp[0][m][0]; w.y = qp[0][m][1]; w.z = qp[1][m][0]; w.w = qp[1][m][1]; *(u32x4*)(Q + off) = w;
+                        w.x = kp[0][m][0]; w.y = kp[0][m][1]; w.z = kp[1][m][0]; w.w = kp[1][m][1]; *(u32x4*)(KE + off) = w; }
+                }
+            }
         } else {
             const int sec = u.pn >> 3, col0 = (u.pn & 7) * BM + wc * 32 + 8 * fq;
             if (sec == 2) {
@@ -254,10 +402,11 @@
                  WS_DEC = WS_SP + 64 * MiB, WS_SS = WS_DEC + 1 * MiB, WS_R_END = WS_SS + 1 * MiB;
 constexpr size_t WS_U = WS_R, WS_ACT = WS_U + 176 * MiB;
 constexpr size_t WS_P2 = WS_R, WS_Y = WS_P2 + 96 * MiB;
-constexpr size_t WS_END = WS_R_END;
+constexpr size_t WS_SSP = WS_R_END, WS_QE2 = WS_SSP + 1 * MiB, WS_OI = WS_QE2 + 32 * MiB, WS_END = WS_OI + 64 * MiB;
 static_assert(WS_ACT + 88 * MiB <= WS_END && WS_Y + 32 * MiB <= WS_END, "ws map");
 
-__device__ __forceinline__ unsigned pk_bf16(float lo, float hi) { return pg8::cvt_pk_bf16(lo, hi); }
+typedef __bf16 bf16x2_t __attribute__((ext_vector_type(2)));
+__device__ __forceinline__ unsigned pk_bf16(float lo, float hi) { bf16x2_t v = {(__bf16)lo, (__bf16)hi}; return __builtin_bit_cast(unsigned, v); }
 __device__ __forceinline__ float bf_lo(unsigned w) { return __uint_as_float(w << 16); }
 __device__ __forceinline__ float bf_hi(unsigned w) { return __uint_as_float(w & 0xffff0000u); }
 __device__ __forceinline__ float bf1(bf16 h) { return __uint_as_float(((unsigned)h) << 16); }
@@ -269,28 +418,73 @@
 __device__ __forceinline__ int lane_id() { int l; asm volatile("v_mbcnt_lo_u32_b32 %0, -1, 0\n\tv_mbcnt_hi_u32_b32 %0, -1, %0" : "=v"(l)); return l; }
 __device__ __forceinline__ float silu_f(float a) { return a * __builtin_amdgcn_rcpf(1.0f + __expf(-a)); }
 
-__device__ __forceinline__ void p0_transpose_item(const float* W, int K, int N, bf16* WT, LAS float* scr, int item, int lane) {
-    const int nblk = N / 32, kb = item / nblk, nb = item % nblk, k0 = 64 * kb, n0 = 32 * nb;
-#pragma unroll 8
-    for (int i = 0; i < 32; ++i) { const int kk = 2 * i + (lane >> 5); scr[kk * 33 + (lane & 31)] = W[(size_t)(k0 + kk) * N + n0 + (lane & 31)]; }
+__device__ __forceinline__ int hg_pos(int idx, int b0) { return 8 * (idx >> 2) + b0 + (idx & 3); }
+struct CvtItem { const float* W; bf16* WT; const float* wk; int K, N, item; int perm; };
+__device__ __forceinline__ void cvt_load(const CvtItem& d, int lane, f32x4 (&v)[8]) {
+    const int nblk = d.N / 32, kb = d.item / nblk, nb = d.item % nblk, k0 = 64 * kb, n0 = 32 * nb;
+#pragma unroll
+    for (int i = 0; i < 8; ++i) { const int kk = i * 8 + (lane >> 3); v[i] = __builtin_nontemporal_load((const f32x4*)(d.W + (size_t)(k0 + kk) * d.N + n0 + 4 * (lane & 7))); }
+}
+__device__ __forceinline__ void cvt_store(const CvtItem& d, int lane, const f32x4 (&v)[8], LAS float* scr) {
+    const int nblk = d.N / 32, kb = d.item / nblk, nb = d.item % nblk, k0 = 64 * kb, n0 = 32 * nb;
+    const int r0 = d.perm == 1 ? (n0 < FF ? (n0 >> 7) * 256 + (n0 & 127) : ((n0 - FF) >> 7) * 256 + 128 + ((n0 - FF) & 127))
+                 : d.perm == 2 ? (n0 < 2048 ? hg_pos(n0 >> 7, 0) * 256 + (n0 & 127) : (n0 < 4096 ? hg_pos((n0 - 2048) >> 7, 0) * 256 + 128 + ((n0 - 2048) & 127) : hg_pos((n0 >> 8) - 16, 4) * 256 + (n0 & 255))) : n0;
+#pragma unroll
+    for (int i = 0; i < 8; ++i) { const int kk = i * 8 + (lane >> 3); LAS float* dd = scr + kk * 33 + 4 * (lane & 7); dd[0] = v[i][0]; dd[1] = v[i][1]; dd[2] = v[i][2]; dd[3] = v[i][3]; }
     asm volatile("s_waitcnt lgkmcnt(0)" ::: "memory");
     const int c = lane & 7;
+    f32x4 wa = {1.f, 1.f, 1.f, 1.f}, wb = {1.f, 1.f, 1.f, 1.f};
+    if (d.wk) { wa = *(const f32x4*)(d.wk + k0 + 8 * c); wb = *(const f32x4*)(d.wk + k0 + 8 * c + 4); }
 #pragma unroll
     for (int j = 0; j < 4; ++j) { const int n = (lane >> 3) + 8 * j; const LAS float* s = scr + (8 * c) * 33 + n;
-        u32x4 o; o.x = pk_bf16(s[0 * 33], s[1 * 33]); o.y = pk_bf16(s[2 * 33], s[3 * 33]); o.z = pk_bf16(s[4 * 33], s[5 * 33]); o.w = pk_bf16(s[6 * 33], s[7 * 33]);
-        *(u32x4*)(WT + (size_t)(n0 + n) * K + k0 + 8 * c) = o; }
+        u32x4 o; o.x = pk_bf16(s[0 * 33] * wa[0], s[1 * 33] * wa[1]); o.y = pk_bf16(s[2 * 33] * wa[2], s[3 * 33] * wa[3]); o.z = pk_bf16(s[4 * 33] * wb[0], s[5 * 33] * wb[1]); o.w = pk_bf16(s[6 * 33] * wb[2], s[7 * 33] * wb[3]);
+        *(u32x4*)(d.WT + (size_t)(r0 + n) * d.K + k0 + 8 * c) = o; }
     asm volatile("s_waitcnt lgkmcnt(0)" ::: "memory");
+}
+constexpr int I_IN = (D / 64) * (NIN / 32), I_OH = (D / 64) * (D / 32), I_UP = (D / 64) * (NUP / 32), I_DN = (FF / 64) * (D / 32), I_SI = (D / 64) * (NSC / 32), I_SO = I_OH;
+constexpr int P0_ITEMS = I_IN + I_OH + I_UP + I_DN + I_SI + I_SO, T3_ITEMS = I_UP + I_DN;
+struct CvtSrc { const float *hin, *hout, *up, *dn, *si, *so, *nffn, *nmix; unsigned char* ws; };
+__device__ __forceinline__ CvtItem p0_item(const CvtSrc& s, int r) {
+    if (r < I_IN) return CvtItem{s.hin, (bf16*)(s.ws + WS_WIN), nullptr, D, NIN, r, 2}; r -= I_IN;
+    if (r < I_OH) return CvtItem{s.hout, (bf16*)(s.ws + WS_WOH), nullptr, D, D, r, 0}; r -= I_OH;
+    if (r < I_UP) return CvtItem{s.up, (bf16*)(s.ws + WS_WUP0), s.nffn, D, NUP, r, 1}; r -= I_UP;
+    if (r < I_DN) return CvtItem{s.dn, (bf16*)(s.ws + WS_WDN0), nullptr, FF, D, r, 0}; r -= I_DN;
+    if (r < I_SI) return CvtItem{s.si, (bf16*)(s.ws + WS_WSI), s.nmix + D, D, NSC, r, 0}; r -= I_SI;
+    return CvtItem{s.so, (bf16*)(s.ws + WS_WSO), nullptr, D, D, r, 0};
+}
+__device__ __forceinline__ CvtItem t3_item(const CvtSrc& s, int r) {
+    if (r < I_UP) return CvtItem{s.up + (size_t)D * NUP, (bf16*)(s.ws + WS_WUP1), s.nffn + D, D, NUP, r, 1};
+    return CvtItem{s.dn + (size_t)FF * D, (bf16*)(s.ws + WS_WDN1), nullptr, FF, D, r - I_UP, 0};
+}
+template <bool T3> __device__ __forceinline__ void cvt_run(const CvtSrc& s, int first, int stride, int nitems, LAS float* scr, int lane) {
+    if (first >= nitems) return;
+    f32x4 cur[8], nxt[8];
+    CvtItem dc = T3 ? t3_item(s, first) : p0_item(s, first);
+    cvt_load(dc, lane, cur);
+    for (int it = first; it < nitems; it += stride) {
+        const bool more = it + stride < nitems;
+        CvtItem dn = dc;
+        if (more) { dn = T3 ? t3_item(s, it + stride) : p0_item(s, it + stride); cvt_load(dn, lane, nxt); }
+        cvt_store(dc, lane, cur, scr);
+        if (more) {
+#pragma unroll
+            for (int i = 0; i < 8; ++i) cur[i] = nxt[i];
+            dc = dn; }
+    }
 }
 
 __device__ __forceinline__ void rms_row_bf16(const float* xrow, const float* w, bf16* orow, int lane) {
     const f32x4* xr = (const f32x4*)xrow + lane; const f32x4* wr = (const f32x4*)w + lane;
     f32x4 v[8]; float s = 0.f;
 #pragma unroll
-    for (int j = 0; j < 8; ++j) { v[j] = xr[64 * j]; s += (v[j][0] * v[j][0] + v[j][1] * v[j][1]) + (v[j][2] * v[j][2] + v[j][3] * v[j][3]); }
+    for (int j = 0; j < 8; ++j) { v[j] = __builtin_nontemporal_load(xr + 64 * j); s += (v[j][0] * v[j][0] + v[j][1] * v[j][1]) + (v[j][2] * v[j][2] + v[j][3] * v[j][3]); }
+    f32x4 gg[8];
+#pragma unroll
+    for (int j = 0; j < 8; ++j) gg[j] = wr[64 * j];
     const float rstd = __builtin_amdgcn_rsqf(wave_sum(s) * (1.0f / D) + EPS);
     u32x2* o8 = (u32x2*)orow + lane;
 #pragma unroll
-    for (int j = 0; j < 8; ++j) { const f32x4 g = wr[64 * j]; u32x2 o; o.x = pk_bf16(v[j][0] * rstd * g[0], v[j][1] * rstd * g[1]); o.y = pk_bf16(v[j][2] * rstd * g[2], v[j][3] * rstd * g[3]); o8[64 * j] = o; }
+    for (int j = 0; j < 8; ++j) { const f32x4 g = gg[j]; u32x2 o; o.x = pk_bf16(v[j][0] * rstd * g[0], v[j][1] * rstd * g[1]); o.y = pk_bf16(v[j][2] * rstd * g[2], v[j][3] * rstd * g[3]); o8[64 * j] = o; }
 }
 __device__ __forceinline__ void rms_row_f32(const float* xrow, const float* w, float* orow, int lane) {
     const f32x4* xr = (const f32x4*)xrow + lane; const f32x4* wr = (const f32x4*)w + lane;
@@ -305,25 +499,28 @@
 
 __device__ __forceinline__ void unpack8(const u32x4 w, float (&f)[8]) { f[0] = bf_lo(w.x); f[1] = bf_hi(w.x); f[2] = bf_lo(w.y); f[3] = bf_hi(w.y); f[4] = bf_lo(w.z); f[5] = bf_hi(w.z); f[6] = bf_lo(w.w); f[7] = bf_hi(w.w); }
 __device__ __forceinline__ void load8f(const float* p, float (&f)[8]) { const f32x4 a = *(const f32x4*)p, b = *(const f32x4*)(p + 4); f[0] = a[0]; f[1] = a[1]; f[2] = a[2]; f[3] = a[3]; f[4] = b[0]; f[5] = b[1]; f[6] = b[2]; f[7] = b[3]; }
-__device__ __forceinline__ void conv_glu_phase(const bf16* U, const float* cw  , bf16* ACT, int gtid, int gthreads) {
-    constexpr int NCG = FF / 8, RS = 16, NSEG = M / RS;
+template <int RS, int SEGSTRIDE> __device__ __forceinline__ void conv_glu_phase(const bf16* U, const float* cw  , bf16* ACT, int gtid, int gthreads) {
+    constexpr int NCG = FF / 8, NSEG = M / SEGSTRIDE;
     for (int it = gtid; it < NCG * NSEG; it += gthreads) {
-        const int jg = it % NCG, seg = it / NCG, c0 = jg * 8, t0 = seg * RS;
+        const int jg = it % NCG, seg = it / NCG, c0 = jg * 8, t0 = seg * SEGSTRIDE;
+        const bool first = (t0 & (SEQ - 1)) == 0;
+        u32x4 rg[RS + 2], rv[RS + 2];
+        const bf16* up = U + (size_t)(first ? t0 : t0 - 2) * NUP + c0;
+#pragma unroll
+        for (int r = 0; r < RS + 2; ++r) { const size_t o = (size_t)(first ? (r < 2 ? 0 : r - 2) : r) * NUP; rg[r] = *(const u32x4*)(up + o); rv[r] = *(const u32x4*)(up + o + FF); }
         float wg[3][8], wv[3][8];
 #pragma unroll
         for (int k = 0; k < 3; ++k) { load8f(cw + k * NUP + c0, wg[k]); load8f(cw + k * NUP + FF + c0, wv[k]); }
         float g2[8], g1[8], v2[8], v1[8];
-        if ((t0 & (SEQ - 1)) == 0) {
+        unpack8(rg[0], g2); unpack8(rg[1], g1); unpack8(rv[0], v2); unpack8(rv[1], v1);
+        if (first) {
 #pragma unroll
             for (int j = 0; j < 8; ++j) { g2[j] = 0.f; g1[j] = 0.f; v2[j] = 0.f; v1[j] = 0.f; }
-        } else {
-            unpack8(*(const u32x4*)(U + (size_t)(t0 - 2) * NUP + c0), g2); unpack8(*(const u32x4*)(U + (size_t)(t0 - 1) * NUP + c0), g1);
-            unpack8(*(const u32x4*)(U + (size_t)(t0 - 2) * NUP + FF + c0), v2); unpack8(*(const u32x4*)(U + (size_t)(t0 - 1) * NUP + FF + c0), v1);
-        }
-#pragma unroll 4
+        }
+#pragma unroll
         for (int r = 0; r < RS; ++r) {
             float g0[8], v0[8];
-            unpack8(*(const u32x4*)(U + (size_t)(t0 + r) * NUP + c0), g0); unpack8(*(const u32x4*)(U + (size_t)(t0 + r) * NUP + FF + c0), v0);
+            unpack8(rg[r + 2], g0); unpack8(rv[r + 2], v0);
             float o[8];
 #pragma unroll
             for (int j = 0; j < 8; ++j) { const float cgv = wg[0][j] * g2[j] + wg[1][j] * g1[j] + wg[2][j] * g0[j]; const float cvv = wv[0][j] * v2[j] + wv[1][j] * v1[j] + wv[2][j] * v0[j];
@@ -334,30 +531,34 @@
     }
 }
 __device__ __forceinline__ void short_conv_phase(const bf16* P2, const float* cw  , bf16* Y, int gtid, int gthreads) {
-    constexpr int NCG = D / 8, RS = 16, NSEG = M / RS;
+    constexpr int NCG = D / 8, RS = 8, NSEG = M / RS;
     for (int it = gtid; it < NCG * NSEG; it += gthreads) {
         const int jg = it % NCG, seg = it / NCG, c0 = jg * 8, t0 = seg * RS;
+        const bool first = (t0 & (SEQ - 1)) == 0;
+        u32x4 rc[RS + 2], rh[RS + 2];
+        const bf16* pp = P2 + (size_t)(first ? t0 : t0 - 2) * NSC + c0;
+#pragma unroll
+        for (int r = 0; r < RS + 2; ++r) { const size_t o = (size_t)(first ? (r < 2 ? 0 : r - 2) : r) * NSC; rc[r] = *(const u32x4*)(pp + o + D); rh[r] = *(const u32x4*)(pp + o + 2 * D); }
+        u32x4 rb[RS];
+#pragma unroll
+        for (int r = 0; r < 4; ++r) rb[r] = *(const u32x4*)(P2 + (size_t)(t0 + r) * NSC + c0);
         float w3[3][8];
 #pragma unroll
         for (int k = 0; k < 3; ++k) load8f(cw + k * D + c0, w3[k]);
         float z2[8], z1[8];
-        if ((t0 & (SEQ - 1)) == 0) {
-#pragma unroll
-            for (int j = 0; j < 8; ++j) { z2[j] = 0.f; z1[j] = 0.f; }
-        } else {
-            float a[8], b[8];
-            unpack8(*(const u32x4*)(P2 + (size_t)(t0 - 2) * NSC + D + c0), a); unpack8(*(const u32x4*)(P2 + (size_t)(t0 - 2) * NSC + 2 * D + c0), b);
-#pragma unroll
-            for (int j = 0; j < 8; ++j) z2[j] = a[j] * b[j];
-            unpack8(*(const u32x4*)(P2 + (size_t)(t0 - 1) * NSC + D + c0), a); unpack8(*(const u32x4*)(P2 + (size_t)(t0 - 1) * NSC + 2 * D + c0), b);
-#pragma unroll
-            for (int j = 0; j < 8; ++j) z1[j] = a[j] * b[j];
-        }
-#pragma unroll 4
+        { float a[8], b[8]; unpack8(rc[0], a); unpack8(rh[0], b);
+#pragma unroll
+          for (int j = 0; j < 8; ++j) z2[j] = first ? 0.f : a[j] * b[j];
+          unpack8(rc[1], a); unpack8(rh[1], b);
+#pragma unroll
+          for (int j = 0; j < 8; ++j) z1[j] = first ? 0.f : a[j] * b[j]; }
+#pragma unroll
         for (int r = 0; r < RS; ++r) {
             float gb[8], a[8], b[8], o[8];
-            const bf16* rp = P2 + (size_t)(t0 + r) * NSC + c0;
-            unpack8(*(const u32x4*)rp, gb); unpack8(*(const u32x4*)(rp + D), a); unpack8(*(const u32x4*)(rp + 2 * D), b);
+            if (r == 2) {
+#pragma unroll
+                for (int q = 4; q < RS; ++q) rb[q] = *(const u32x4*)(P2 + (size_t)(t0 + q) * NSC + c0); }
+            unpack8(rb[r], gb); unpack8(rc[r + 2], a); unpack8(rh[r + 2], b);
 #pragma unroll
             for (int j = 0; j < 8; ++j) { const float z0 = a[j] * b[j]; o[j] = gb[j] * (w3[0][j] * z2[j] + w3[1][j] * z1[j] + w3[2][j] * z0); z2[j] = z1[j]; z1[j] = z0; }
             u32x4 w; w.x = pk_bf16(o[0], o[1]); w.y = pk_bf16(o[2], o[3]); w.z = pk_bf16(o[4], o[5]); w.w = pk_bf16(o[6], o[7]);
@@ -367,102 +568,113 @@
 }
 
 __device__ __forceinline__ f32x4 mma_t(const bf16x8 a, const bf16x8 b, const f32x4 c) { return __builtin_amdgcn_mfma_f32_16x16x32_bf16(b, a, c, 0, 0, 0); }
-constexpr int QE_LD = 136, KT_LD = 72;
-constexpr int R1_QE = 0, R1_KE = R1_QE + 64 * QE_LD * 2, R1_KDT = R1_KE + 64 * QE_LD * 2, R1_VT = R1_KDT + 128 * KT_LD * 2, R1_AM = R1_VT + 128 * KT_LD * 2, R1_TOT = R1_AM + 64 * KT_LD * 2, R1_END = R1_TOT + 4 * 128 * 4;
+constexpr int KT_LD = 72;
+constexpr int R1_KET = 0, R1_VT = R1_KET + 128 * KT_LD * 2, R1_AM = R1_VT + 128 * KT_LD * 2, R1_END = R1_AM + 64 * KT_LD * 2;
 static_assert(R1_END <= 131072, "R1 LDS");
 
-__device__ __forceinline__ void r1_phase(unsigned char* lds, bf16* Q, const float* LOGF, const bf16* V, float* OINTRA, float* UT, float* DEC, int nblk, int blk, const int wid, const int lane) {
+__device__ __forceinline__ void r1_phase(unsigned char* lds, const bf16* QE, const bf16* KE, const bf16* V, bf16* OINTRA, bf16* UT, int nblk, int blk, const int wid, const int lane) {
     const int tid = wid * 64 + lane, fr = lane & 15, fq = lane >> 4;
-    bf16* sQE = (bf16*)(lds + R1_QE); bf16* sKE = (bf16*)(lds + R1_KE); bf16* sKDT = (bf16*)(lds + R1_KDT); bf16* sVT = (bf16*)(lds + R1_VT); bf16* sAM = (bf16*)(lds + R1_AM); float* sTOT = (float*)(lds + R1_TOT);
+    bf16* sKET = (bf16*)(lds + R1_KET); bf16* sVT = (bf16*)(lds + R1_VT); bf16* sAM = (bf16*)(lds + R1_AM);
     const int seg = tid >> 7, d = tid & 127;
+    unsigned short kn[16], vn[16];
+    if (blk < NTASK) { const int bh = blk >> 6, c = blk & 63, b_ = bh >> 4, h = bh & 15, m0 = b_ * SEQ + c * 64; const size_t gb = (size_t)(m0 + seg * 16) * D + h * HD + d;
+#pragma unroll
+        for (int i = 0; i < 16; ++i) { kn[i] = KE[gb + (size_t)i * D]; vn[i] = V[gb + (size_t)i * D]; } }
     for (int task = blk; task < NTASK; task += nblk) {
         const int bh = task >> 6, c = task & 63, b_ = bh >> 4, h = bh & 15, m0 = b_ * SEQ + c * 64;
-        const size_t gbase = (size_t)(m0 + seg * 16) * D + h * HD + d;
-        float lf[16], cs[16];
-#pragma unroll
-        for (int i = 0; i < 16; ++i) lf[i] = LOGF[gbase + (size_t)i * D];
-        float run = 0.f;
-#pragma unroll
-        for (int i = 0; i < 16; ++i) { run += lf[i]; cs[i] = run; }
-        sTOT[seg * 128 + d] = run;
-        __syncthreads();
-        const float t0 = sTOT[d], t1 = sTOT[128 + d], t2 = sTOT[256 + d], t3 = sTOT[384 + d];
-        const float off = (seg > 0 ? t0 : 0.f) + (seg > 1 ? t1 : 0.f) + (seg > 2 ? t2 : 0.f);
-        const float rref = t0 + t1, blast = (t0 + t1) + (t2 + t3);
-        unsigned kdp[8], vtp[8];
-#pragma unroll
-        for (int i = 0; i < 16; i += 2) {
-            float kd2[2]; unsigned short vraw[2];
-#pragma unroll
-            for (int e = 0; e < 2; ++e) { const int ii = i + e; const float bb = cs[ii] + off; const float qv = bf1(Q[gbase + (size_t)ii * D]); const float kk = 1.0f - __expf(lf[ii]);
-                const float qe = qv * __expf(bb - rref), ke = kk * __expf(rref - bb); kd2[e] = kk * __expf(blast - bb);
-                const int t = seg * 16 + ii;
-                sQE[t * QE_LD + d] = (bf16)(pk_bf16(qe, 0.f) & 0xffffu); sKE[t * QE_LD + d] = (bf16)(pk_bf16(ke, 0.f) & 0xffffu);
-                Q[gbase + (size_t)ii * D] = (bf16)(pk_bf16(qv * __expf(bb), 0.f) & 0xffffu);
-                vraw[e] = V[gbase + (size_t)ii * D]; }
-            kdp[i >> 1] = pk_bf16(kd2[0], kd2[1]); vtp[i >> 1] = (unsigned)vraw[0] | ((unsigned)vraw[1] << 16);
-        }
-        { u32x4 w0, w1; w0.x = kdp[0]; w0.y = kdp[1]; w0.z = kdp[2]; w0.w = kdp[3]; w1.x = kdp[4]; w1.y = kdp[5]; w1.z = kdp[6]; w1.w = kdp[7];
-          *(u32x4*)(sKDT + d * KT_LD + seg * 16) = w0; *(u32x4*)(sKDT + d * KT_LD + seg * 16 + 8) = w1;
-          w0.x = vtp[0]; w0.y = vtp[1]; w0.z = vtp[2]; w0.w = vtp[3]; w1.x = vtp[4]; w1.y = vtp[5]; w1.z = vtp[6]; w1.w = vtp[7];
+        bf16x8 fa[2][4], fb[2][4];
+#pragma unroll
+        for (int q = 0; q < 2; ++q) { const int id = wid * 2 + q, ti = id >> 2, sj = id & 3;
+            if (sj <= ti) {
+#pragma unroll
+                for (int kk = 0; kk < 4; ++kk) { fa[q][kk] = *(const bf16x8*)(QE + (size_t)(m0 + ti * 16 + fr) * D + h * HD + kk * 32 + fq * 8); fb[q][kk] = *(const bf16x8*)(KE + (size_t)(m0 + sj * 16 + fr) * D + h * HD + kk * 32 + fq * 8); } } }
+        { u32x4 w0, w1;
+          w0.x = kn[0] | ((unsigned)kn[1] << 16); w0.y = kn[2] | ((unsigned)kn[3] << 16); w0.z = kn[4] | ((unsigned)kn[5] << 16); w0.w = kn[6] | ((unsigned)kn[7] << 16);
+          w1.x = kn[8] | ((unsigned)kn[9] << 16); w1.y = kn[10] | ((unsigned)kn[11] << 16); w1.z = kn[12] | ((unsigned)kn[13] << 16); w1.w = kn[14] | ((unsigned)kn[15] << 16);
+          *(u32x4*)(sKET + d * KT_LD + seg * 16) = w0; *(u32x4*)(sKET + d * KT_LD + seg * 16 + 8) = w1;
+          w0.x = vn[0] | ((unsigned)vn[1] << 16); w0.y = vn[2] | ((unsigned)vn[3] << 16); w0.z = vn[4] | ((unsigned)vn[5] << 16); w0.w = vn[6] | ((unsigned)vn[7] << 16);
+          w1.x = vn[8] | ((unsigned)vn[9] << 16); w1.y = vn[10] | ((unsigned)vn[11] << 16); w1.z = vn[12] | ((unsigned)vn[13] << 16); w1.w = vn[14] | ((unsigned)vn[15] << 16);
           *(u32x4*)(sVT + d * KT_LD + seg * 16) = w0; *(u32x4*)(sVT + d * KT_LD + seg * 16 + 8) = w1; }
-        if (seg == 0) DEC[(size_t)task * 128 + d] = __expf(blast);
-        __syncthreads();
+        if (task + nblk < NTASK) { const int tn = task + nblk, bhn = tn >> 6, cn = tn & 63, bn = bhn >> 4, hn = bhn & 15, m0n = bn * SEQ + cn * 64; const size_t gb = (size_t)(m0n + seg * 16) * D + hn * HD + d;
+#pragma unroll
+            for (int i = 0; i < 16; ++i) { kn[i] = KE[gb + (size_t)i * D]; vn[i] = V[gb + (size_t)i * D]; } }
 #pragma unroll
         for (int q = 0; q < 2; ++q) { const int id = wid * 2 + q, ti = id >> 2, sj = id & 3; f32x4 acc = {0.f, 0.f, 0.f, 0.f};
             if (sj <= ti) {
 #pragma unroll
-                for (int kk = 0; kk < 4; ++kk) { const bf16x8 a = *(const bf16x8*)(sQE + (ti * 16 + fr) * QE_LD + kk * 32 + fq * 8), b = *(const bf16x8*)(sKE + (sj * 16 + fr) * QE_LD + kk * 32 + fq * 8); acc = mma_t(a, b, acc); }
+                for (int kk = 0; kk < 4; ++kk) acc = mma_t(fa[q][kk], fb[q][kk], acc);
                 const int t = ti * 16 + fr, s0 = sj * 16 + 4 * fq;
 #pragma unroll
                 for (int j = 0; j < 4; ++j) if (s0 + j > t) acc[j] = 0.f;
             }
             u32x2 w; w.x = pk_bf16(acc[0], acc[1]); w.y = pk_bf16(acc[2], acc[3]);
             *(u32x2*)(sAM + (ti * 16 + fr) * KT_LD + sj * 16 + 4 * fq) = w; }
+        __syncthreads();
         { const bf16x8 a0 = *(const bf16x8*)(sVT + (wid * 16 + fr) * KT_LD + fq * 8), a1 = *(const bf16x8*)(sVT + (wid * 16 + fr) * KT_LD + 32 + fq * 8);
-          float* up = UT + (size_t)task * 16384 + (size_t)(wid * 16 + fr) * 128 + 4 * fq;
-#pragma unroll
-          for (int dj = 0; dj < 8; ++dj) { const bf16x8 b0 = *(const bf16x8*)(sKDT + (dj * 16 + fr) * KT_LD + fq * 8), b1 = *(const bf16x8*)(sKDT + (dj * 16 + fr) * KT_LD + 32 + fq * 8);
-              f32x4 acc = {0.f, 0.f, 0.f, 0.f}; acc = mma_t(a0, b0, acc); acc = mma_t(a1, b1, acc); *(f32x4*)(up + dj * 16) = acc; } }
+          bf16* up = UT + (size_t)task * 16384 + (size_t)(wid * 16 + fr) * 128 + 4 * fq;
+#pragma unroll
+          for (int dj = 0; dj < 8; ++dj) { const bf16x8 b0 = *(const bf16x8*)(sKET + (dj * 16 + fr) * KT_LD + fq * 8), b1 = *(const bf16x8*)(sKET + (dj * 16 + fr) * KT_LD + 32 + fq * 8);
+              f32x4 acc = {0.f, 0.f, 0.f, 0.f}; acc = mma_t(a0, b0, acc); acc = mma_t(a1, b1, acc); u32x2 w; w.x = pk_bf16(acc[0], acc[1]); w.y = pk_bf16(acc[2], acc[3]); *(u32x2*)(up + dj * 16) = w; } }
+        { const int ti = wid >> 1; const bf16x8 a0 = *(const bf16x8*)(sAM + (ti * 16 + fr) * KT_LD + fq * 8), a1 = *(const bf16x8*)(sAM + (ti * 16 + fr) * KT_LD + 32 + fq * 8);
+          bf16* op = OINTRA + (size_t)(m0 + ti * 16 + fr) * D + h * HD + 4 * fq;
+#pragma unroll
+          for (int q = 0; q < 4; ++q) { const int vj = (wid & 1) * 4 + q; const bf16x8 b0 = *(const bf16x8*)(sVT + (vj * 16 + fr) * KT_LD + fq * 8), b1 = *(const bf16x8*)(sVT + (vj * 16 + fr) * KT_LD + 32 + fq * 8);
+              f32x4 acc = {0.f, 0.f, 0.f, 0.f}; acc = mma_t(a0, b0, acc); acc = mma_t(a1, b1, acc); u32x2 w; w.x = pk_bf16(acc[0], acc[1]); w.y = pk_bf16(acc[2], acc[3]); *(u32x2*)(op + vj * 16) = w; } }
         __syncthreads();
-        { const int ti = wid >> 1; const bf16x8 a0 = *(const bf16x8*)(sAM + (ti * 16 + fr) * KT_LD + fq * 8), a1 = *(const bf16x8*)(sAM + (ti * 16 + fr) * KT_LD + 32 + fq * 8);
-          float* op = OINTRA + (size_t)(m0 + ti * 16 + fr) * D + h * HD + 4 * fq;
-#pragma unroll
-          for (int q = 0; q < 4; ++q) { const int vj = (wid & 1) * 4 + q; const bf16x8 b0 = *(const bf16x8*)(sVT + (vj * 16 + fr) * KT_LD + fq * 8), b1 = *(const bf16x8*)(sVT + (vj * 16 + fr) * KT_LD + 32 + fq * 8);
-              f32x4 acc = {0.f, 0.f, 0.f, 0.f}; acc = mma_t(a0, b0, acc); acc = mma_t(a1, b1, acc); *(f32x4*)(op + vj * 16) = acc; } }
-        __syncthreads();
-    }
-}
-__device__ __forceinline__ void r2_phase(const float* UT, const float* DEC, bf16* SP, int gtid, int gthreads) {
+    }
+}
+__device__ __forceinline__ void r2_phase(const bf16* UT, const float* VEC, bf16* SP, int gtid, int gthreads) {
     for (int e = gtid; e < 32 * 4096; e += gthreads) {
         const int bh = e >> 12, rem = e & 4095, d4 = (rem & 31) * 4;
         f32x4 S = {0.f, 0.f, 0.f, 0.f};
-#pragma unroll 8
-        for (int c = 0; c < 64; ++c) { const size_t task = (size_t)bh * 64 + c;
-            u32x2 w; w.x = pk_bf16(S[0], S[1]); w.y = pk_bf16(S[2], S[3]); *(u32x2*)(SP + task * 16384 + (size_t)rem * 4) = w;
-            const f32x4 u = *(const f32x4*)(UT + task * 16384 + (size_t)rem * 4), dc = *(const f32x4*)(DEC + task * 128 + d4);
-            S = dc * S + u; }
-    }
-}
-__device__ __forceinline__ void r3_phase(const bf16* QE2, const bf16* SP, const float* OINTRA, const bf16* G, const float* gain, bf16* OG, float* SS, int gw, int ngw, int lane) {
+        for (int c0 = 0; c0 < 64; c0 += 8) {
+            u32x2 uw[8]; f32x4 er[8], ebr[8], dc[8];
+#pragma unroll
+            for (int i = 0; i < 8; ++i) { const size_t task = (size_t)bh * 64 + c0 + i;
+                uw[i] = *(const u32x2*)(UT + task * 16384 + (size_t)rem * 4);
+                er[i] = *(const f32x4*)(VEC + task * 128 + d4); ebr[i] = *(const f32x4*)(VEC + 2048 * 128 + task * 128 + d4); dc[i] = *(const f32x4*)(VEC + 2 * 2048 * 128 + task * 128 + d4); }
+#pragma unroll
+            for (int i = 0; i < 8; ++i) { const size_t task = (size_t)bh * 64 + c0 + i;
+                const f32x4 Sp = S * er[i];
+                u32x2 w; w.x = pk_bf16(Sp[0], Sp[1]); w.y = pk_bf16(Sp[2], Sp[3]); *(u32x2*)(SP + task * 16384 + (size_t)rem * 4) = w;
+                const f32x4 u = {bf_lo(uw[i].x), bf_hi(uw[i].x), bf_lo(uw[i].y), bf_hi(uw[i].y)};
+                S = dc[i] * S + ebr[i] * u; }
+        }
+    }
+}
+struct R3Set { bf16x8 a[4]; bf16x8 b[4][4]; u32x2 oi[4]; u32x2 g[4]; f32x4 gn[4]; };
+__device__ __forceinline__ void r3_load(R3Set& s, int un, const bf16* QE2, const bf16* SP, const bf16* OINTRA, const bf16* G, const float* gain, int fr, int fq) {
+    const int task = un >> 3, ti = (un >> 1) & 3, half = un & 1, bh = task >> 6, c = task & 63, b_ = bh >> 4, h = bh & 15, row = b_ * SEQ + c * 64 + ti * 16 + fr;
+    const bf16* ap = QE2 + (size_t)row * D + h * HD + fq * 8;
+#pragma unroll
+    for (int kk = 0; kk < 4; ++kk) s.a[kk] = *(const bf16x8*)(ap + kk * 32);
+    const bf16* sp = SP + (size_t)task * 16384 + (size_t)(half * 64 + fr) * 128 + fq * 8; const size_t obase = (size_t)row * D + h * HD + half * 64 + 4 * fq;
+#pragma unroll
+    for (int q = 0; q < 4; ++q) { s.oi[q] = *(const u32x2*)(OINTRA + obase + q * 16); s.g[q] = *(const u32x2*)(G + obase + q * 16); s.gn[q] = *(const f32x4*)(gain + h * HD + half * 64 + q * 16 + 4 * fq);
+#pragma unroll
+        for (int kk = 0; kk < 4; ++kk) s.b[q][kk] = *(const bf16x8*)(sp + (size_t)q * 16 * 128 + kk * 32); }
+}
+__device__ __forceinline__ void r3_phase(const bf16* QE2, const bf16* SP, const bf16* OINTRA, const bf16* G, const float* gain, bf16* OG, float* SSO, int gw, int ngw, int lane) {
     const int fr = lane & 15, fq = lane >> 4;
-    for (int un = gw; un < NTASK * 4; un += ngw) {
-        const int task = un >> 2, ti = un & 3, bh = task >> 6, c = task & 63, b_ = bh >> 4, h = bh & 15, row = b_ * SEQ + c * 64 + ti * 16 + fr;
-        const bf16* ap = QE2 + (size_t)row * D + h * HD + fq * 8; bf16x8 a[4];
-#pragma unroll
-        for (int kk = 0; kk < 4; ++kk) a[kk] = *(const bf16x8*)(ap + kk * 32);
-        const bf16* sp = SP + (size_t)task * 16384 + (size_t)fr * 128 + fq * 8; const size_t obase = (size_t)row * D + h * HD + 4 * fq;
+    R3Set cur, nxt;
+    if (gw < NTASK * 8) r3_load(cur, gw, QE2, SP, OINTRA, G, gain, fr, fq);
+    for (int un = gw; un < NTASK * 8; un += ngw) {
+        const bool more = un + ngw < NTASK * 8;
+        if (more) r3_load(nxt, un + ngw, QE2, SP, OINTRA, G, gain, fr, fq);
+        const int task = un >> 3, ti = (un >> 1) & 3, half = un & 1, bh = task >> 6, c = task & 63, b_ = bh >> 4, h = bh & 15, row = b_ * SEQ + c * 64 + ti * 16 + fr;
+        const size_t obase = (size_t)row * D + h * HD + half * 64 + 4 * fq;
         float ssum = 0.f;
 #pragma unroll
-        for (int vj = 0; vj < 8; ++vj) { f32x4 acc = *(const f32x4*)(OINTRA + obase + vj * 16);
-#pragma unroll
-            for (int kk = 0; kk < 4; ++kk) { const bf16x8 b = *(const bf16x8*)(sp + (size_t)vj * 16 * 128 + kk * 32); acc = mma_t(a[kk], b, acc); }
+        for (int q = 0; q < 4; ++q) { f32x4 acc = {bf_lo(cur.oi[q].x), bf_hi(cur.oi[q].x), bf_lo(cur.oi[q].y), bf_hi(cur.oi[q].y)};
+            const f32x4 gn = cur.gn[q];
+#pragma unroll
+            for (int kk = 0; kk < 4; ++kk) acc = mma_t(cur.a[kk], cur.b[q][kk], acc);
             ssum += (acc[0] * acc[0] + acc[1] * acc[1]) + (acc[2] * acc[2] + acc[3] * acc[3]);
-            const f32x4 gn = *(const f32x4*)(gain + h * HD + vj * 16 + 4 * fq); const u32x2 gw2 = *(const u32x2*)(G + obase + vj * 16);
-            u32x2 w; w.x = pk_bf16(acc[0] * gn[0] * bf_lo(gw2.x), acc[1] * gn[1] * bf_hi(gw2.x)); w.y = pk_bf16(acc[2] * gn[2] * bf_lo(gw2.y), acc[3] * gn[3] * bf_hi(gw2.y));
-            *(u32x2*)(OG + obase + vj * 16) = w; }
+            u32x2 w; w.x = pk_bf16(acc[0] * gn[0] * bf_lo(cur.g[q].x), acc[1] * gn[1] * bf_hi(cur.g[q].x)); w.y = pk_bf16(acc[2] * gn[2] * bf_lo(cur.g[q].y), acc[3] * gn[3] * bf_hi(cur.g[q].y));
+            *(u32x2*)(OG + obase + q * 16) = w; }
         ssum += __shfl_xor(ssum, 16); ssum += __shfl_xor(ssum, 32);
-        if (fq == 0) SS[(size_t)row * 16 + h] = ssum;
+        if (fq == 0) unsafeAtomicAdd(SSO + row, ssum);
+        if (more) cur = nxt;
     }
 }
 
@@ -536,85 +748,74 @@
     if (lo < 0) cg::this_grid().sync();
     volatile LAS unsigned* bst = (volatile LAS unsigned*)((LAS unsigned char*)lds + 131072 + 1024);
     unsigned* bar = (unsigned*)ws;
-    if (hi - lo > 1) {
+    {
         if (wave == 0) { const int l0 = lane_id(); if (l0 < 2) bst[l0] = 0u; if (l0 == 0) (void)xb_add(&bar[XB_XCNT(xb_xcc_id())], 1u); }
         __syncthreads();
     }
-#define SEAM(k) do { if ((k) + 1 < hi) xcd_barrier(bar, bst, wave, (unsigned)G_); } while (0)
+#define SEAM(k) do { xcd_barrier(bar, bst, wave, (unsigned)G_); } while (0)
 #define RUN_GEMM(MODE, KC, Aptr, Bptr, NN, SETUP) do { pg8::Gemm g{(const bf16*)(Aptr), (const bf16*)(Bptr), M, (NN), (KC)}; pg8::Epi<MODE, KC> E{}; SETUP; \
         pg8::StaticOrder S; S.init(M, (NN), G_, blk); pg8::gemm_phase<pg8::Epi<MODE, KC>, pg8::StaticOrder, true, true>((LAS unsigned char*)lds, g, S, E, wave); } while (0)
-    if (IN(PH_P0)) { LANE_SETUP();
+    { LANE_SETUP();
         LAS float* scr = (LAS float*)((LAS unsigned char*)lds + wave * 16384);
-        constexpr int I_IN = (D / 64) * (NIN / 32), I_OH = (D / 64) * (D / 32), I_UP = (D / 64) * (NUP / 32), I_DN = (FF / 64) * (D / 32), I_SI = (D / 64) * (NSC / 32), I_SO = I_OH;
-        constexpr int NITEMS = I_IN + I_OH + 2 * I_UP + 2 * I_DN + I_SI + I_SO;
-        for (int it = gw; it < NITEMS; it += ngw) {
-            int r = it;
-            if (r < I_IN) { p0_transpose_item(args.in[3], D, NIN, (bf16*)(ws + WS_WIN), scr, r, lane); continue; } r -= I_IN;
-            if (r < I_OH) { p0_transpose_item(args.in[6], D, D, (bf16*)(ws + WS_WOH), scr, r, lane); continue; } r -= I_OH;
-            if (r < I_UP) { p0_transpose_item(args.in[10], D, NUP, (bf16*)(ws + WS_WUP0), scr, r, lane); continue; } r -= I_UP;
-            if (r < I_DN) { p0_transpose_item(args.in[12], FF, D, (bf16*)(ws + WS_WDN0), scr, r, lane); continue; } r -= I_DN;
-            if (r < I_SI) { p0_transpose_item(args.in[7], D, NSC, (bf16*)(ws + WS_WSI), scr, r, lane); continue; } r -= I_SI;
-            if (r < I_SO) { p0_transpose_item(args.in[9], D, D, (bf16*)(ws + WS_WSO), scr, r, lane); continue; } r -= I_SO;
-            if (r < I_UP) { p0_transpose_item(args.in[10] + (size_t)D * NUP, D, NUP, (bf16*)(ws + WS_WUP1), scr, r, lane); continue; } r -= I_UP;
-            p0_transpose_item(args.in[12] + (size_t)FF * D, FF, D, (bf16*)(ws + WS_WDN1), scr, r, lane);
-        }
+        { const CvtSrc cs{args.in[3], args.in[6], args.in[10], args.in[12], args.in[7], args.in[9], args.in[2], args.in[1], ws};
+          cvt_run<false>(cs, gw, ngw, P0_ITEMS, scr, lane); }
         for (int m = gw; m < M; m += ngw) rms_row_bf16(args.in[0] + (size_t)m * D, args.in[1], XN + (size_t)m * D, lane);
+        for (int i = gtid; i < 5 * M; i += gthreads) ((float*)(ws + WS_SSP))[i] = 0.f;
         SEAM(PH_P0);
     }
-    if (IN(PH_G1)) {
-        RUN_GEMM(2, 2048, XN, ws + WS_WIN, NIN, (E.Q = (bf16*)(ws + WS_Q), E.LOGF = (float*)(ws + WS_LOGF), E.V = (bf16*)(ws + WS_V), E.G = (bf16*)(ws + WS_G), E.lbt = args.in[4]));
-        SEAM(PH_G1);
-    }
-    if (IN(PH_R1)) { LANE_SETUP();
-#ifndef NO_R1
-        r1_phase(lds, (bf16*)(ws + WS_Q), (const float*)(ws + WS_LOGF), (const bf16*)(ws + WS_V), (float*)(ws + WS_LOGF), (float*)(ws + WS_UT), (float*)(ws + WS_DEC), G_, blk, wave, lane);
-#endif
-        SEAM(PH_R1);
-    }
-    if (IN(PH_R2)) { LANE_SETUP();
-#ifndef NO_R2
-        r2_phase((const float*)(ws + WS_UT), (const float*)(ws + WS_DEC), (bf16*)(ws + WS_SP), gtid, gthreads);
-#endif
-        SEAM(PH_R2);
-    }
-    if (IN(PH_R3)) { LANE_SETUP();
-#ifndef NO_R3
-        r3_phase((const bf16*)(ws + WS_Q), (const bf16*)(ws + WS_SP), (const float*)(ws + WS_LOGF), (const bf16*)(ws + WS_G), args.in[5], (bf16*)(ws + WS_V), (float*)(ws + WS_SS), gw, ngw, lane);
-#endif
-        SEAM(PH_R3);
-    }
-    if (IN(PH_G2)) {
-        RUN_GEMM(1, 2048, ws + WS_V, ws + WS_WOH, D, (E.out = H, E.res = args.in[0], E.ss = (const float*)(ws + WS_SS)));
+#pragma nounroll
+    for (int L = 0; L < 2; ++L) {
+        if (L == 0) {
+            RUN_GEMM(4, 2048, XN, ws + WS_WIN, NIN, (E.Q = (bf16*)(ws + WS_Q), E.KE = (bf16*)(ws + WS_LOGF), E.LOGF = (float*)(ws + WS_LOGF + 32 * MiB), E.V = (bf16*)(ws + WS_V), E.G = (bf16*)(ws + WS_G), E.lbt = args.in[4]));
+            SEAM(PH_G1);
+            { LANE_SETUP();
+              r1_phase(lds, (const bf16*)(ws + WS_Q), (const bf16*)(ws + WS_LOGF), (const bf16*)(ws + WS_V), (bf16*)(ws + WS_OI), (bf16*)(ws + WS_UT), G_, blk, wave, lane); }
+            SEAM(PH_R1);
+            { LANE_SETUP();
+              r2_phase((const bf16*)(ws + WS_UT), (const float*)(ws + WS_LOGF + 32 * MiB), (bf16*)(ws + WS_SP), gtid, gthreads); }
+            SEAM(PH_R2);
+            { LANE_SETUP();
+              r3_phase((const bf16*)(ws + WS_Q), (const bf16*)(ws + WS_SP), (const bf16*)(ws + WS_OI), (const bf16*)(ws + WS_G), args.in[5], (bf16*)(ws + WS_V), (float*)(ws + WS_SSP) + 3 * M, gw, ngw, lane); }
+            SEAM(PH_R3);
+        } else {
+            RUN_GEMM(0, 2048, XN, ws + WS_WSI, NSC, (E.O = (bf16*)(ws + WS_P2), E.ldc = NSC, E.ssp_in = (const float*)(ws + WS_SSP) + 1 * M));
+            SEAM(PH_G5);
+            { LANE_SETUP();
+              short_conv_phase((const bf16*)(ws + WS_P2), args.in[8], (bf16*)(ws + WS_Y), gtid, gthreads); }
+            SEAM(PH_C2);
+        }
+        RUN_GEMM(1, 2048, ws + (L ? WS_Y : WS_V), ws + (L ? WS_WSO : WS_WOH), D, (E.out = nullptr, E.res = args.in[0], E.resb = L ? (const bf16*)XN : (const bf16*)nullptr, E.ss = L ? (const float*)nullptr : (const float*)(ws + WS_SSP) + 3 * M, E.hb = XN, E.ssp_out = (float*)(ws + WS_SSP) + (L ? 2 * M : 0)));
         SEAM(PH_G2);
-    }
-    if (IN(PH_N1)) { LANE_SETUP(); for (int m = gw; m < M; m += ngw) rms_row_bf16(H + (size_t)m * D, args.in[2], XN + (size_t)m * D, lane); SEAM(PH_N1); }
-    if (IN(PH_G3)) { RUN_GEMM(0, 2048, XN, ws + WS_WUP0, NUP, (E.O = (bf16*)(ws + WS_U), E.ldc = NUP)); SEAM(PH_G3); }
-    if (IN(PH_C1)) { LANE_SETUP();
-#ifndef NO_CONV
-        conv_glu_phase((const bf16*)(ws + WS_U), args.in[11], (bf16*)(ws + WS_ACT), gtid, gthreads);
-#endif
+        RUN_GEMM(3, 2048, XN, ws + (L ? WS_WUP1 : WS_WUP0), NUP, (E.O = (bf16*)(ws + WS_ACT), E.Ub = (bf16*)(ws + WS_U), E.cw = args.in[11] + (L ? 3 * NUP : 0), E.ssp_in = (const float*)(ws + WS_SSP) + (L ? 2 * M : 0)));
+        if (L == 0) {
+            const int nrem = ((NUP / 256) * (M / 256)) % G_, first_idle = nrem, nconv = G_ - first_idle;
+            if (blk >= first_idle) { LANE_SETUP();
+                LAS float* scr = (LAS float*)((LAS unsigned char*)lds + wave * 16384);
+                const CvtSrc cs{args.in[3], args.in[6], args.in[10], args.in[12], args.in[7], args.in[9], args.in[2], args.in[1], ws};
+                cvt_run<true>(cs, (blk - first_idle) * NWAVES + wave, nconv * NWAVES, T3_ITEMS, scr, lane); }
+        }
+        SEAM(PH_G3);
+        { LANE_SETUP();
+          conv_glu_phase<2, 64>((const bf16*)(ws + WS_U), args.in[11] + (L ? 3 * NUP : 0), (bf16*)(ws + WS_ACT), gtid, gthreads); }
         SEAM(PH_C1);
-    }
-    if (IN(PH_G4)) { RUN_GEMM(1, 5632, ws + WS_ACT, ws + WS_WDN0, D, (E.out = H, E.res = H, E.ss = nullptr)); SEAM(PH_G4); }
-    if (IN(PH_N2)) { LANE_SETUP(); for (int m = gw; m < M; m += ngw) rms_row_bf16(H + (size_t)m * D, args.in[1] + D, XN + (size_t)m * D, lane); SEAM(PH_N2); }
-    if (IN(PH_G5)) { RUN_GEMM(0, 2048, XN, ws + WS_WSI, NSC, (E.O = (bf16*)(ws + WS_P2), E.ldc = NSC)); SEAM(PH_G5); }
-    if (IN(PH_C2)) { LANE_SETUP();
-#ifndef NO_CONV
-        short_conv_phase((const bf16*)(ws + WS_P2), args.in[8], (bf16*)(ws + WS_Y), gtid, gthreads);
-#endif
-        SEAM(PH_C2);
-    }
-    if (IN(PH_G6)) { RUN_GEMM(1, 2048, ws + WS_Y, ws + WS_WSO, D, (E.out = H, E.res = H, E.ss = nullptr)); SEAM(PH_G6); }
-    if (IN(PH_N3)) { LANE_SETUP(); for (int m = gw; m < M; m += ngw) rms_row_bf16(H + (size_t)m * D, args.in[2] + D, XN + (size_t)m * D, lane); SEAM(PH_N3); }
-    if (IN(PH_G7)) { RUN_GEMM(0, 2048, XN, ws + WS_WUP1, NUP, (E.O = (bf16*)(ws + WS_U), E.ldc = NUP)); SEAM(PH_G7); }
-    if (IN(PH_C3)) { LANE_SETUP();
-#ifndef NO_CONV
-        conv_glu_phase((const bf16*)(ws + WS_U), args.in[11] + 3 * NUP, (bf16*)(ws + WS_ACT), gtid, gthreads);
-#endif
-        SEAM(PH_C3);
-    }
-    if (IN(PH_G8)) { RUN_GEMM(1, 5632, ws + WS_ACT, ws + WS_WDN1, D, (E.out = H, E.res = H, E.ss = nullptr)); SEAM(PH_G8); }
-    if (IN(PH_FN)) { LANE_SETUP(); for (int m = gw; m < M; m += ngw) rms_row_f32(H + (size_t)m * D, args.in[13], H + (size_t)m * D, lane); }
+        RUN_GEMM(1, 5632, ws + WS_ACT, ws + (L ? WS_WDN1 : WS_WDN0), D, (E.out = nullptr, E.res = nullptr, E.resb = XN, E.ss = nullptr, E.hb = XN, E.ssp_out = (float*)(ws + WS_SSP) + (L ? 4 * M : 1 * M)));
+        SEAM(PH_G4);
+    }
+    { LANE_SETUP();
+        const float* ssq = (const float*)(ws + WS_SSP) + 4 * M; const f32x4* wr = (const f32x4*)args.in[13];
+        constexpr int NIT = M * (D / 8);
+        for (int it0 = gtid; it0 < NIT; it0 += 4 * gthreads) {
+            u32x4 hw[4]; float sq[4]; const int c8 = (it0 & 255) * 8; const f32x4 g0 = wr[c8 >> 2], g1 = wr[(c8 >> 2) + 1];
+#pragma unroll
+            for (int k = 0; k < 4; ++k) { const int it = it0 + k * gthreads; if (it < NIT) { const int row = it >> 8; hw[k] = __builtin_nontemporal_load((const u32x4*)(XN + (size_t)row * D + c8)); sq[k] = ssq[row]; } }
+#pragma unroll
+            for (int k = 0; k < 4; ++k) { const int it = it0 + k * gthreads; if (it < NIT) { const int row = it >> 8;
+                const float rstd = __builtin_amdgcn_rsqf(sq[k] * (1.0f / D) + EPS);
+                f32x4 o0 = {bf_lo(hw[k].x), bf_hi(hw[k].x), bf_lo(hw[k].y), bf_hi(hw[k].y)}, o1 = {bf_lo(hw[k].z), bf_hi(hw[k].z), bf_lo(hw[k].w), bf_hi(hw[k].w)};
+                o0 = o0 * rstd * g0; o1 = o1 * rstd * g1;
+                f32x4* op = (f32x4*)(H + (size_t)row * D + c8); __builtin_nontemporal_store(o0, op); __builtin_nontemporal_store(o1, op + 1); } }
+        }
+    }
 #undef IN
 #undef LANE_SETUP
 #undef SEAM
```

After: 1.899 ms. 15.7% less time.
